# Performance work log

Measured on AMD Instinct MI355X. Metric: run time of the kernel, lower is better.

Reference implementation:

```python
"""One inference step of a hybrid decoder trunk: parallel GLA + S5 branches merged by
per-channel sigmoid gates, wrapped in a macaron pair of half-step SwiGLU FFNs, with
16 learned meta tokens prepended to prompt sequences.

Per layer (pre-RMSNorm everywhere, plain residual adds):
  h = h + 0.5 * SwiGLU_1(RMSNorm(h))
  u = RMSNorm(h); z = u @ w_in   (single combined projection, columns split into
      GLA q | k | v | output-gate r | gate low-rank | S5 input | branch gate GLA | branch gate S5)
  GLA branch: chunked gated linear attention (4 heads, dk=128, dv=256, low-rank
      data-dependent forget gate), per-head RMSNorm, * silu(r), project to D_MODEL
  S5 branch: 64 channel groups of 16, each driving a 64-dim complex diagonal state
      (ZOH discretisation, associative scan), y = Re(C h) + D u, gelu, GLU -> D_MODEL
  h = h + (sigmoid(gate_gla) * gla + sigmoid(gate_s5) * s5) @ w_out
  h = h + 0.5 * SwiGLU_2(RMSNorm(h))
Final RMSNorm.

Inputs:
  x_prompt (BATCH, SEQ, D_MODEL), x_sample (DEC_BATCH, DEC_SEQ, D_MODEL)
  state_gla   (DEPTH, DEC_BATCH, GLA_HEADS, GLA_DK, GLA_DV)
  state_s5_re (DEPTH, DEC_BATCH, S5_GROUPS, S5_STATE)
  state_s5_im (DEPTH, DEC_BATCH, S5_GROUPS, S5_STATE)
  weights (per-layer ones with a leading DEPTH axis)
Returns the tuple
  (y_prompt        (BATCH, SEQ, D_MODEL),
   y_sample        (DEC_BATCH, DEC_SEQ, D_MODEL),
   gla_prompt      (DEPTH, BATCH, GLA_HEADS, GLA_DK, GLA_DV),
   s5_re_prompt    (DEPTH, BATCH, S5_GROUPS, S5_STATE),
   s5_im_prompt    (DEPTH, BATCH, S5_GROUPS, S5_STATE),
   gla_sample      (DEPTH, DEC_BATCH, GLA_HEADS, GLA_DK, GLA_DV),
   s5_re_sample    (DEPTH, DEC_BATCH, S5_GROUPS, S5_STATE),
   s5_im_sample    (DEPTH, DEC_BATCH, S5_GROUPS, S5_STATE))
"""
import math
import jax, jax.numpy as jnp
from jax import lax

D_MODEL = 1024
BATCH = 8
SEQ = 2048
DEPTH = 1
DEC_BATCH = 128
DEC_SEQ = 4

N_META = 16
D_FF = 2816
GLA_HEADS = 4
GLA_DK = D_MODEL // (2 * GLA_HEADS)
GLA_DV = D_MODEL // GLA_HEADS
GLA_GATE_RANK = 16
GLA_GATE_TAU = 16.0
GLA_CHUNK = 64
S5_WIDTH = D_MODEL
S5_GROUP = 16
S5_GROUPS = S5_WIDTH // S5_GROUP
S5_STATE = 64
EPS = 1e-6
IN_SPLITS = (GLA_HEADS * GLA_DK, GLA_HEADS * GLA_DK, GLA_HEADS * GLA_DV, GLA_HEADS * GLA_DV,
             GLA_GATE_RANK, S5_WIDTH, D_MODEL, D_MODEL)
IN_COLS = sum(IN_SPLITS)


F32 = jnp.float32


def _rmsnorm(x, gain):
    x32 = x.astype(F32)
    y = x32 * lax.rsqrt(jnp.mean(x32 * x32, axis=-1, keepdims=True) + EPS)
    return (y * gain.astype(F32)).astype(x.dtype)


def _swiglu(x, w_gate, w_up, w_down):
    return (jax.nn.silu(x @ w_gate) * (x @ w_up)) @ w_down


def _gla_chunked(q, k, v, g, s0, chunk):
    """q,k,g: (B,H,L,dk); v: (B,H,L,dv); s0: (B,H,dk,dv); g = log forget gate.
    Exact chunked form of S_t = diag(exp g_t) S_{t-1} + k_t^T v_t, o_t = q_t S_t."""
    bsz, nh, L, dk = q.shape
    dv = v.shape[-1]
    n = L // chunk
    q = q.reshape(bsz, nh, n, chunk, dk)
    k = k.reshape(bsz, nh, n, chunk, dk)
    v = v.reshape(bsz, nh, n, chunk, dv)
    g = g.reshape(bsz, nh, n, chunk, dk)
    b = jnp.cumsum(g, axis=3)
    b_last = b[:, :, :, -1:, :]
    qe = q * jnp.exp(b)
    ke = k * jnp.exp(-b)
    kd = k * jnp.exp(b_last - b)
    mask = jnp.tril(jnp.ones((chunk, chunk), dtype=bool))
    scores = jnp.einsum('bhncd,bhnsd->bhncs', qe, ke)
    o_intra = jnp.einsum('bhncs,bhnse->bhnce', jnp.where(mask, scores, 0.0), v)
    chunk_kv = jnp.einsum('bhnsd,bhnse->bhnde', kd, v)
    decay = jnp.exp(b_last[:, :, :, 0, :])

    def step(s, inp):
        dec, kv = inp
        return dec[..., None] * s + kv, s

    s_final, s_in = lax.scan(step, s0, (jnp.moveaxis(decay, 2, 0), jnp.moveaxis(chunk_kv, 2, 0)))
    s_in = jnp.moveaxis(s_in, 0, 2)
    o_inter = jnp.einsum('bhncd,bhnde->bhnce', qe, s_in)
    return (o_intra + o_inter).reshape(bsz, nh, L, dv), s_final


def _lin_comb(left, right):
    a1, b1 = left
    a2, b2 = right
    return a1 * a2, a2 * b1 + b2


def _s5(u, s_re, s_im, p):
    """u: (B,L,S5_WIDTH); state (B,G,P) as re/im. Returns y (B,L,S5_WIDTH) f32 and last state."""
    bsz, L, _ = u.shape
    uc = u.astype(F32).reshape(bsz, L, S5_GROUPS, S5_GROUP)
    lam = lax.complex(p["s5_a_re"].astype(F32), p["s5_a_im"].astype(F32))
    dt = jnp.exp(p["s5_log_dt"].astype(F32))[:, None]
    a_bar = jnp.exp(lam * dt)
    b_bar = ((a_bar - 1.0) / lam)[:, :, None] * lax.complex(p["s5_b_re"].astype(F32), p["s5_b_im"].astype(F32))
    c = lax.complex(p["s5_c_re"].astype(F32), p["s5_c_im"].astype(F32))
    bu = jnp.einsum('blgc,gpc->blgp', uc.astype(jnp.complex64), b_bar)
    h0 = lax.complex(s_re.astype(F32), s_im.astype(F32))
    bu = bu.at[:, 0].add(a_bar * h0)
    a_seq = jnp.broadcast_to(a_bar, bu.shape)
    _, hs = lax.associative_scan(_lin_comb, (a_seq, bu), axis=1)
    y = jnp.real(jnp.einsum('gcp,blgp->blgc', c, hs)) + p["s5_d"].astype(F32) * uc
    return y.reshape(bsz, L, S5_WIDTH), hs[:, -1]


def _layer(h, s_gla, s5_re, s5_im, segments, p):
    bsz, L, _ = h.shape
    dt = h.dtype
    h = h + 0.5 * _swiglu(_rmsnorm(h, p["norm_ffn1"]), p["ffn1_w_gate"], p["ffn1_w_up"], p["ffn1_w_down"])
    u = _rmsnorm(h, p["norm_mix"])
    z = u @ p["w_in"]
    offsets = []
    acc = 0
    for w in IN_SPLITS[:-1]:
        acc += w
        offsets.append(acc)
    q, k, v, r, g_lr, u_s5, gate_a, gate_b = jnp.split(z, offsets, axis=-1)

    g = jax.nn.log_sigmoid((g_lr @ p["gla_w_gate_up"] + p["gla_b_gate"]).astype(F32)) / GLA_GATE_TAU

    def heads(x, d):
        return x.reshape(bsz, L, GLA_HEADS, d).transpose(0, 2, 1, 3).astype(F32)

    qh = heads(q, GLA_DK) * (GLA_DK ** -0.5)
    kh = heads(k, GLA_DK)
    vh = heads(v, GLA_DV)
    gh = heads(g, GLA_DK)
    s = s_gla.astype(F32)
    outs = []
    start = 0
    for seg_len, chunk in segments:
        sl = slice(start, start + seg_len)
        o_seg, s = _gla_chunked(qh[:, :, sl], kh[:, :, sl], vh[:, :, sl], gh[:, :, sl], s, chunk)
        outs.append(o_seg)
        start += seg_len
    o = jnp.concatenate(outs, axis=2)
    o = o * lax.rsqrt(jnp.mean(o * o, axis=-1, keepdims=True) + EPS)
    o = o.transpose(0, 2, 1, 3).reshape(bsz, L, GLA_HEADS * GLA_DV) * p["gla_norm"].astype(F32)
    gla_out = (o.astype(dt) * jax.nn.silu(r)) @ p["gla_w_out"]

    y5, h5_last = _s5(u_s5, s5_re, s5_im, p)
    y5 = jax.nn.gelu(y5).astype(dt)
    s5_out = (y5 @ p["s5_w_glu_a"]) * jax.nn.sigmoid(y5 @ p["s5_w_glu_b"])

    merged = jax.nn.sigmoid(gate_a) * gla_out + jax.nn.sigmoid(gate_b) * s5_out
    h = h + merged @ p["w_out"]
    h = h + 0.5 * _swiglu(_rmsnorm(h, p["norm_ffn2"]), p["ffn2_w_gate"], p["ffn2_w_up"], p["ffn2_w_down"])
    return (h, s.astype(s_gla.dtype), jnp.real(h5_last).astype(s5_re.dtype),
            jnp.imag(h5_last).astype(s5_im.dtype))


def setup_inputs(seed: int = 0) -> dict:
    key = jax.random.key(seed)
    ks = iter(jax.random.split(key, 48))

    def nrm(shape, scale):
        return jax.random.normal(next(ks), shape, F32) * scale

    def gain(shape):
        return 1.0 + nrm(shape, 0.01)

    Dp = DEPTH
    d = {}
    d["x_prompt"] = nrm((BATCH, SEQ, D_MODEL), 1.0)
    d["x_sample"] = nrm((DEC_BATCH, DEC_SEQ, D_MODEL), 1.0)
    d["state_gla"] = nrm((Dp, DEC_BATCH, GLA_HEADS, GLA_DK, GLA_DV), 0.5)
    d["state_s5_re"] = nrm((Dp, DEC_BATCH, S5_GROUPS, S5_STATE), 0.1)
    d["state_s5_im"] = nrm((Dp, DEC_BATCH, S5_GROUPS, S5_STATE), 0.1)
    d["meta_tokens"] = nrm((N_META, D_MODEL), 1.0)
    d["norm_ffn1"] = gain((Dp, D_MODEL))
    d["ffn1_w_gate"] = nrm((Dp, D_MODEL, D_FF), D_MODEL ** -0.5)
    d["ffn1_w_up"] = nrm((Dp, D_MODEL, D_FF), D_MODEL ** -0.5)
    d["ffn1_w_down"] = nrm((Dp, D_FF, D_MODEL), D_FF ** -0.5)
    d["norm_mix"] = gain((Dp, D_MODEL))
    d["w_in"] = nrm((Dp, D_MODEL, IN_COLS), D_MODEL ** -0.5)
    d["gla_w_gate_up"] = nrm((Dp, GLA_GATE_RANK, GLA_HEADS * GLA_DK), GLA_GATE_RANK ** -0.5)
    d["gla_b_gate"] = nrm((Dp, GLA_HEADS * GLA_DK), 0.1)
    d["gla_norm"] = gain((Dp, GLA_HEADS * GLA_DV))
    d["gla_w_out"] = nrm((Dp, GLA_HEADS * GLA_DV, D_MODEL), (GLA_HEADS * GLA_DV) ** -0.5)
    d["s5_a_re"] = -0.5 + nrm((Dp, S5_GROUPS, S5_STATE), 0.01)
    d["s5_a_im"] = jnp.pi * jnp.arange(S5_STATE, dtype=F32) + nrm((Dp, S5_GROUPS, S5_STATE), 0.01)
    d["s5_log_dt"] = jax.random.uniform(next(ks), (Dp, S5_GROUPS), F32,
                                        minval=math.log(0.001), maxval=math.log(0.1))
    d["s5_b_re"] = nrm((Dp, S5_GROUPS, S5_STATE, S5_GROUP), (2 * S5_GROUP) ** -0.5)
    d["s5_b_im"] = nrm((Dp, S5_GROUPS, S5_STATE, S5_GROUP), (2 * S5_GROUP) ** -0.5)
    d["s5_c_re"] = nrm((Dp, S5_GROUPS, S5_GROUP, S5_STATE), (2 * S5_STATE) ** -0.5)
    d["s5_c_im"] = nrm((Dp, S5_GROUPS, S5_GROUP, S5_STATE), (2 * S5_STATE) ** -0.5)
    d["s5_d"] = nrm((Dp, S5_GROUPS, S5_GROUP), 1.0)
    d["s5_w_glu_a"] = nrm((Dp, S5_WIDTH, D_MODEL), S5_WIDTH ** -0.5)
    d["s5_w_glu_b"] = nrm((Dp, S5_WIDTH, D_MODEL), S5_WIDTH ** -0.5)
    d["w_out"] = nrm((Dp, D_MODEL, D_MODEL), D_MODEL ** -0.5)
    d["norm_ffn2"] = gain((Dp, D_MODEL))
    d["ffn2_w_gate"] = nrm((Dp, D_MODEL, D_FF), D_MODEL ** -0.5)
    d["ffn2_w_up"] = nrm((Dp, D_MODEL, D_FF), D_MODEL ** -0.5)
    d["ffn2_w_down"] = nrm((Dp, D_FF, D_MODEL), D_FF ** -0.5)
    d["norm_final"] = gain((D_MODEL,))
    return d


def reference(x_prompt, x_sample, state_gla, state_s5_re, state_s5_im, meta_tokens,
              norm_ffn1, ffn1_w_gate, ffn1_w_up, ffn1_w_down, norm_mix, w_in,
              gla_w_gate_up, gla_b_gate, gla_norm, gla_w_out,
              s5_a_re, s5_a_im, s5_log_dt, s5_b_re, s5_b_im, s5_c_re, s5_c_im, s5_d,
              s5_w_glu_a, s5_w_glu_b, w_out, norm_ffn2, ffn2_w_gate, ffn2_w_up, ffn2_w_down,
              norm_final):
    layer_params = dict(
        norm_ffn1=norm_ffn1, ffn1_w_gate=ffn1_w_gate, ffn1_w_up=ffn1_w_up, ffn1_w_down=ffn1_w_down,
        norm_mix=norm_mix, w_in=w_in, gla_w_gate_up=gla_w_gate_up, gla_b_gate=gla_b_gate,
        gla_norm=gla_norm, gla_w_out=gla_w_out, s5_a_re=s5_a_re, s5_a_im=s5_a_im,
        s5_log_dt=s5_log_dt, s5_b_re=s5_b_re, s5_b_im=s5_b_im, s5_c_re=s5_c_re, s5_c_im=s5_c_im,
        s5_d=s5_d, s5_w_glu_a=s5_w_glu_a, s5_w_glu_b=s5_w_glu_b, w_out=w_out,
        norm_ffn2=norm_ffn2, ffn2_w_gate=ffn2_w_gate, ffn2_w_up=ffn2_w_up, ffn2_w_down=ffn2_w_down)
    bsz = x_prompt.shape[0]
    dt = x_prompt.dtype
    meta = jnp.broadcast_to(meta_tokens.astype(dt)[None], (bsz, N_META, D_MODEL))
    h_p = jnp.concatenate([meta, x_prompt], axis=1)
    h_s = x_sample
    prompt_segments = ((N_META, N_META), (SEQ, GLA_CHUNK))
    sample_segments = ((DEC_SEQ, DEC_SEQ),)
    gla_p, re_p, im_p, gla_s, re_s, im_s = [], [], [], [], [], []
    for layer in range(DEPTH):
        p = {name: w[layer] for name, w in layer_params.items()}
        zero_gla = jnp.zeros((bsz, GLA_HEADS, GLA_DK, GLA_DV), state_gla.dtype)
        zero_s5 = jnp.zeros((bsz, S5_GROUPS, S5_STATE), state_s5_re.dtype)
        h_p, sg, sr, si = _layer(h_p, zero_gla, zero_s5, zero_s5, prompt_segments, p)
        gla_p.append(sg); re_p.append(sr); im_p.append(si)
        h_s, sg, sr, si = _layer(h_s, state_gla[layer], state_s5_re[layer], state_s5_im[layer],
                                 sample_segments, p)
        gla_s.append(sg); re_s.append(sr); im_s.append(si)
    y_prompt = _rmsnorm(h_p[:, N_META:], norm_final)
    y_sample = _rmsnorm(h_s, norm_final)
    return (y_prompt, y_sample, jnp.stack(gla_p), jnp.stack(re_p), jnp.stack(im_p),
            jnp.stack(gla_s), jnp.stack(re_s), jnp.stack(im_s))
```

## Files before the change

kernel.hip:

```cpp
#include <hip/hip_runtime.h>
#include <cstdio>
#include <cstdint>

#define LAS __attribute__((address_space(3)))
#define GAS __attribute__((address_space(1)))
typedef unsigned short bf16_t;
typedef short bf16x8 __attribute__((ext_vector_type(8)));
typedef float f32x2 __attribute__((ext_vector_type(2)));
typedef float f32x4 __attribute__((ext_vector_type(4)));
typedef float f32x16 __attribute__((ext_vector_type(16)));
typedef unsigned u32x2 __attribute__((ext_vector_type(2)));
typedef unsigned u32x4 __attribute__((ext_vector_type(4)));
typedef GAS unsigned gu32;

#ifndef MK_PER_PHASE
#define MK_PER_PHASE 0
#endif

constexpr int D = 1024, FF = 2816, NBATCH = 8, SEQ = 2048, DECB = 128, DECS = 4, NMETA = 16;
constexpr int NH = 4, DK = 128, DV = 256, GRANK = 16, S5G = 64, S5C = 16, S5P = 64;
constexpr int R_PROMPT = NBATCH * SEQ;
constexpr int R_SAMPLE = DECB * DECS;
constexpr int R_TOK = R_PROMPT + R_SAMPLE;
constexpr int R_META = R_TOK;
constexpr int R_ALL = R_TOK + NMETA;
constexpr int R_PAD = 17152;
constexpr int ZC = 4096, ZQ = 0, ZK = 512, ZV = 1024, ZR = 2048, ZU = 3072;
constexpr int NWIN = 6400;
constexpr float EPS = 1e-6f;
constexpr size_t O_YP = 0, O_YS = 16777216, O_GLAP = 17301504, O_S5RP = 18350080, O_S5IP = 18382848, O_GLAS = 18415616, O_S5RS = 35192832, O_S5IS = 35717120, O_END = 36241408;
constexpr size_t WS_CTL = 0, CTL_ZERO_BYTES = 65536;
constexpr size_t WS_SSQ = 65536;
constexpr size_t WS_GLR = WS_SSQ + (size_t)R_PAD * 16 * 4;
constexpr size_t WS_ABAR = WS_GLR + (size_t)R_ALL * 16 * 4;
constexpr size_t WS_BBAR = WS_ABAR + 64 * 64 * 2 * 4;
constexpr size_t WS_W = 2883584;
constexpr size_t WS_WT1 = WS_W, WS_WD1 = WS_WT1 + (size_t)5632 * 1024 * 2, WS_WIN = WS_WD1 + (size_t)1024 * 2816 * 2, WS_WGO = WS_WIN + (size_t)NWIN * 1024 * 2,
                 WS_WGLU = WS_WGO + (size_t)1024 * 1024 * 2, WS_WO = WS_WGLU + (size_t)2048 * 1024 * 2, WS_WT2 = WS_WO + (size_t)1024 * 1024 * 2, WS_WD2 = WS_WT2 + (size_t)5632 * 1024 * 2;
constexpr size_t WS_REGA = WS_WD2 + (size_t)1024 * 2816 * 2;
constexpr size_t WS_REGB = WS_REGA + (size_t)R_ALL * ZC * 2;
constexpr size_t WS_END = WS_REGB + (size_t)R_TOK * 2048 * 2;
static_assert(WS_BBAR + 64 * 64 * 32 * 4 <= WS_W, "small tables");
static_assert((size_t)R_PAD * FF * 2 <= (size_t)R_ALL * ZC * 2, "HID fits REGA");
static_assert(WS_END <= 268435456, "workspace map must fit 256 MiB");
constexpr int CW_BAR = 4096;
constexpr int LDS_BYTES = 147456, MISC_OFF = 143360;

#define LDS_WAIT() asm volatile("s_waitcnt lgkmcnt(0)" ::: "memory")
#define VM_WAIT() asm volatile("s_waitcnt vmcnt(0)" ::: "memory")
__device__ __forceinline__ unsigned f2bf(float f) { unsigned u = __builtin_bit_cast(unsigned, f); return (u + 0x7fffu + ((u >> 16) & 1u)) >> 16; }
__device__ __forceinline__ unsigned pk2(float lo, float hi) { return f2bf(lo) | (f2bf(hi) << 16); }
__device__ __forceinline__ float bf2f(unsigned short h) { return __builtin_bit_cast(float, (unsigned)h << 16); }
__device__ __forceinline__ float bflo(unsigned w) { return __builtin_bit_cast(float, w << 16); }
__device__ __forceinline__ float bfhi(unsigned w) { return __builtin_bit_cast(float, w & 0xffff0000u); }
__device__ __forceinline__ float fast_exp(float x) { return __builtin_amdgcn_exp2f(x * 1.44269504089f); }
__device__ __forceinline__ float sigmoidf(float x) { return __builtin_amdgcn_rcpf(1.0f + fast_exp(-x)); }
__device__ __forceinline__ float siluf(float x) { return x * sigmoidf(x); }
__device__ __forceinline__ float gelu_tanh(float x) { const float u = 0.7978845608f * (x + 0.044715f * x * x * x); return x * sigmoidf(2.0f * u); }
__device__ __forceinline__ float wave_sum(float v) {
#pragma unroll
    for (int o = 1; o < 64; o <<= 1) v += __shfl_xor(v, o);
    return v;
}

namespace pg8 {
constexpr int BM = 256, BK = 64, HALF = 128, HTB = HALF * BK * 2, STAGE_BYTES = 8 * HTB, NXCD = 8, WGM = 8;
__host__ __device__ __forceinline__ int lds_byte(int r, int c) { const int st = (r >> 4) * 2 + (c >> 5), rr = r & 15, cc = c & 31, ob = rr * 64 + cc * 2; return st * 1024 + (ob ^ (((ob >> 9) & 1) << 5)); }
__host__ __device__ __forceinline__ void stage_rc(int b, int& R, int& C) { const int st = b / 1024, sb = b % 1024, swz = sb ^ (((sb >> 9) & 1) << 5); R = (st >> 1) * 16 + swz / 64; C = (st & 1) * 32 + (swz % 64) / 2; }
__host__ __device__ __forceinline__ int perm32(int rho) { const int n = rho >> 4, i = rho & 15; return 8 * (i >> 2) + 4 * n + (i & 3); }

struct Unit { int pm, pn; };
struct Gemm { const bf16_t* A; const bf16_t* Bt; int M, N, K, lda; };

struct StaticOrder {
    int nM, nN, nwg, G, c;
    __device__ void init(int M, int N, int G_, int c_) { nM = M / BM; nN = N / BM; nwg = nM * nN; G = G_; c = c_; }
    __device__ bool next(int i, Unit& u) const {
        const long L = (long)i * G + c; if (L >= nwg) return false;
        int wgid = (int)L; { const int q = nwg / NXCD, r = nwg % NXCD, xcd = wgid % NXCD, off = wgid / NXCD; wgid = (xcd < r ? xcd * (q + 1) : r * (q + 1) + (xcd - r) * q) + off; }
        const int nig = WGM * nN, gid = wgid / nig, fm = gid * WGM, gsz = (nM - fm) < WGM ? (nM - fm) : WGM;
        u.pm = fm + ((wgid % nig) % gsz); u.pn = (wgid % nig) / gsz; return true;
    }
};

template <class Epi>
__device__ __forceinline__ void gemm_phase(LAS unsigned char* lds, const Gemm g, const StaticOrder& S, const Epi& E) {
    const int tid = threadIdx.x, wid = __builtin_amdgcn_readfirstlane(tid >> 6), lane = tid & 63, wr = wid >> 2, wc = wid & 3, fr = lane & 15, fq = lane >> 4;
    const int K = g.K, nt = K / BK;
    unsigned voffA[2], voffB[2];
#pragma unroll
    for (int i = 0; i < 2; ++i) { int R, C; stage_rc(tid * 16 + i * 8192, R, C); const int Rb = (R & ~31) + perm32(R & 31);
        voffA[i] = (unsigned)(R * g.lda + C) * 2u; voffB[i] = (unsigned)(Rb * K + C) * 2u; }
    const size_t kstep = (size_t)(BK * 2);
    const size_t hstepA = (size_t)HALF * g.lda * 2, tstepA = 2 * hstepA;
    const size_t hstepB = (size_t)HALF * K * 2, tstepB = 2 * hstepB;
    const unsigned ldsw = (unsigned)wid * 1024u;
    const int aoff = lds_byte(wr * 64 + fr, fq * 8), boff = lds_byte(wc * 32 + fr, fq * 8);
#define PG8_SA(b, h) (((b) * 2 + (h)) * HTB)
#define PG8_SB(b, h) ((4 + (b) * 2 + (h)) * HTB)
#define PG8_STAGE(bufoff, gbase, voff) do { _Pragma("unroll") for (int _i = 0; _i < 2; ++_i) \
        __builtin_amdgcn_global_load_lds((const unsigned*)((const char*)(gbase) + (voff)[_i]), (LAS unsigned*)(lds + (bufoff) + ldsw + _i * 8192), 16, 0, 0); } while (0)
#define PG8_LDA(dst, b, h) do { _Pragma("unroll") for (int m = 0; m < 4; ++m) _Pragma("unroll") for (int k = 0; k < 2; ++k) dst[m][k] = *(const LAS bf16x8*)(lds + PG8_SA(b, h) + aoff + m * 2048 + k * 1024); } while (0)
#define PG8_LDB(dst, b, h) do { _Pragma("unroll") for (int n = 0; n < 2; ++n) _Pragma("unroll") for (int k = 0; k < 2; ++k) dst[n][k] = *(const LAS bf16x8*)(lds + PG8_SB(b, h) + boff + n * 2048 + k * 1024); } while (0)
#define PG8_MMA(ai, bj, At, Bt) do { __builtin_amdgcn_s_setprio(1); _Pragma("unroll") for (int m = 0; m < 4; ++m) _Pragma("unroll") for (int n = 0; n < 2; ++n) _Pragma("unroll") for (int k = 0; k < 2; ++k) \
        acc[ai][bj][m][n] = __builtin_amdgcn_mfma_f32_16x16x32_bf16(Bt[n][k], At[m][k], acc[ai][bj][m][n], 0, 0, 0); __builtin_amdgcn_s_setprio(0); } while (0)
#define PG8_WAIT_V(n) asm volatile("s_waitcnt vmcnt(" #n ")" ::: "memory")
#define PG8_WAIT_L(n) asm volatile("s_waitcnt lgkmcnt(" #n ")" ::: "memory")
#define PG8_BAR __builtin_amdgcn_s_barrier()
#define PG8_SCHED __builtin_amdgcn_sched_barrier(0)
    Unit cur, nxt; int ui = 0;
    if (!S.next(0, cur)) return;
    f32x4 acc[2][2][4][2];
#pragma unroll
    for (int a = 0; a < 2; ++a)
#pragma unroll
        for (int b = 0; b < 2; ++b)
#pragma unroll
            for (int m = 0; m < 4; ++m)
#pragma unroll
                for (int n = 0; n < 2; ++n) acc[a][b][m][n] = (f32x4){0.f, 0.f, 0.f, 0.f};
    bf16x8 At[4][2], B0[2][2], B1[2][2];
    const char* cA = (const char*)g.A + (size_t)cur.pm * tstepA; const char* cB = (const char*)g.Bt + (size_t)cur.pn * tstepB;
    PG8_STAGE(PG8_SB(0, 0), cB, voffB); PG8_STAGE(PG8_SB(0, 1), cB + hstepB, voffB); PG8_STAGE(PG8_SA(0, 0), cA, voffA); PG8_STAGE(PG8_SA(0, 1), cA + hstepA, voffA);
    if (wr == 1) PG8_BAR;
    PG8_WAIT_V(2); PG8_BAR;
    PG8_STAGE(PG8_SB(1, 0), cB + kstep, voffB); PG8_STAGE(PG8_SA(1, 0), cA + kstep, voffA); PG8_STAGE(PG8_SB(1, 1), cB + hstepB + kstep, voffB);
    PG8_WAIT_V(6); PG8_BAR;
    for (;;) {
        const bool has_next = S.next(ui + 1, nxt);
        const char* nA = has_next ? (const char*)g.A + (size_t)nxt.pm * tstepA : cA; const char* nB = has_next ? (const char*)g.Bt + (size_t)nxt.pn * tstepB : cB;
        for (int t = 0; t < nt; t += 2) {
            const bool last = (t == nt - 2);
            const char* a1 = cA + (size_t)(t + 1) * kstep;
            const char* a2 = last ? nA : cA + (size_t)(t + 2) * kstep; const char* b2 = last ? nB : cB + (size_t)(t + 2) * kstep;
            const char* a3 = a2 + kstep; const char* b3 = b2 + kstep;
            PG8_LDB(B0, 0, 0); PG8_LDB(B1, 0, 1); PG8_SCHED; PG8_LDA(At, 0, 0); PG8_STAGE(PG8_SA(1, 1), a1 + hstepA, voffA);
            PG8_WAIT_V(8); PG8_WAIT_L(0); PG8_BAR; PG8_MMA(0, 0, At, B0); PG8_MMA(0, 1, At, B1); PG8_BAR; PG8_SCHED;
            PG8_LDA(At, 0, 1); PG8_STAGE(PG8_SB(0, 0), b2, voffB); PG8_STAGE(PG8_SB(0, 1), b2 + hstepB, voffB); PG8_STAGE(PG8_SA(0, 0), a2, voffA);
            PG8_WAIT_V(8); PG8_WAIT_L(0); PG8_BAR; PG8_MMA(1, 0, At, B0); PG8_MMA(1, 1, At, B1); PG8_BAR; PG8_SCHED;
            PG8_LDB(B0, 1, 0); PG8_LDB(B1, 1, 1); PG8_SCHED; PG8_LDA(At, 1, 0); PG8_STAGE(PG8_SA(0, 1), a2 + hstepA, voffA);
            PG8_WAIT_V(8); PG8_WAIT_L(0); PG8_BAR; PG8_MMA(0, 0, At, B0); PG8_MMA(0, 1, At, B1); PG8_BAR; PG8_SCHED;
            PG8_LDA(At, 1, 1); PG8_STAGE(PG8_SB(1, 0), b3, voffB); PG8_STAGE(PG8_SB(1, 1), b3 + hstepB, voffB); PG8_STAGE(PG8_SA(1, 0), a3, voffA);
            PG8_WAIT_V(8); PG8_WAIT_L(0); PG8_BAR; PG8_MMA(1, 0, At, B0); PG8_MMA(1, 1, At, B1); PG8_BAR; PG8_SCHED;
        }
        if (wr == 0) PG8_BAR;
        E(acc, cur, wr, wc, fr, fq);
        if (!has_next) break;
#pragma unroll
        for (int a = 0; a < 2; ++a)
#pragma unroll
            for (int b = 0; b < 2; ++b)
#pragma unroll
                for (int m = 0; m < 4; ++m)
#pragma unroll
                    for (int n = 0; n < 2; ++n) acc[a][b][m][n] = (f32x4){0.f, 0.f, 0.f, 0.f};
        cur = nxt; cA = nA; cB = nB; ++ui;
        if (wr == 1) PG8_BAR;
    }
    PG8_WAIT_V(0);
    PG8_BAR;
#undef PG8_SA
#undef PG8_SB
#undef PG8_STAGE
#undef PG8_LDA
#undef PG8_LDB
#undef PG8_MMA
#undef PG8_WAIT_V
#undef PG8_WAIT_L
#undef PG8_BAR
#undef PG8_SCHED
}

__device__ __forceinline__ float row_rstd(const float* ssq, int row) {
    const f32x4* p = (const f32x4*)(ssq + (size_t)row * 16); const f32x4 a = p[0], b = p[1], c = p[2], d = p[3];
    const float s = ((a.x + a.y) + (a.z + a.w)) + ((b.x + b.y) + (b.z + b.w)) + ((c.x + c.y) + (c.z + c.w)) + ((d.x + d.y) + (d.z + d.w));
    return __builtin_amdgcn_rsqf(s * (1.0f / 1024.0f) + EPS);
}
struct EpiGU {
    bf16_t* O; int ldo; const float* ssq;
    __device__ __forceinline__ void operator()(const f32x4 (&acc)[2][2][4][2], const Unit& u, int wr, int wc, int fr, int fq) const {
        const int col0 = u.pn * 128 + wc * 32 + 8 * fq;
#pragma unroll
        for (int ai = 0; ai < 2; ++ai)
#pragma unroll
            for (int m = 0; m < 4; ++m) { const int row = u.pm * BM + ai * HALF + wr * 64 + m * 16 + fr; const float rs = row_rstd(ssq, row);
                u32x4 w; unsigned* wp = (unsigned*)&w;
#pragma unroll
                for (int n = 0; n < 2; ++n) { const f32x4 gt = acc[ai][0][m][n] * rs, up = acc[ai][1][m][n] * rs;
                    wp[2 * n] = pk2(siluf(gt[0]) * up[0], siluf(gt[1]) * up[1]); wp[2 * n + 1] = pk2(siluf(gt[2]) * up[2], siluf(gt[3]) * up[3]); }
                *(u32x4*)(O + (size_t)row * ldo + col0) = w; }
    }
};
struct EpiRes {
    int mode;
    const float* xp; const float* xs; const float* meta; float* H; bf16_t* XB; float* ssq; float alpha;
    __device__ __forceinline__ void operator()(const f32x4 (&acc)[2][2][4][2], const Unit& u, int wr, int wc, int fr, int fq) const {
#pragma unroll
        for (int ai = 0; ai < 2; ++ai)
#pragma unroll
            for (int m = 0; m < 4; ++m) { const int row = u.pm * BM + ai * HALF + wr * 64 + m * 16 + fr;
                const float* bp;
                if (mode == 1) bp = H + (size_t)row * D;
                else bp = row < R_PROMPT ? xp + (size_t)row * D : row < R_TOK ? xs + (size_t)(row - R_PROMPT) * D : row < R_ALL ? meta + (size_t)(row - R_TOK) * D : nullptr;
                float ss = 0.f;
#pragma unroll
                for (int bj = 0; bj < 2; ++bj) { const int col = u.pn * BM + bj * HALF + wc * 32 + 8 * fq; f32x4 o[2];
#pragma unroll
                    for (int n = 0; n < 2; ++n) { const f32x4 b = bp ? *(const f32x4*)(bp + col + 4 * n) : (f32x4){0.f, 0.f, 0.f, 0.f}; o[n] = b + acc[ai][bj][m][n] * alpha;
                        if (row < R_TOK) *(f32x4*)(H + (size_t)row * D + col + 4 * n) = o[n];
                        ss += (o[n][0] * o[n][0] + o[n][1] * o[n][1]) + (o[n][2] * o[n][2] + o[n][3] * o[n][3]); }
                    if (XB) { u32x4 w; w.x = pk2(o[0][0], o[0][1]); w.y = pk2(o[0][2], o[0][3]); w.z = pk2(o[1][0], o[1][1]); w.w = pk2(o[1][2], o[1][3]); *(u32x4*)(XB + (size_t)row * D + col) = w; } }
                ss += __shfl_xor(ss, 16); ss += __shfl_xor(ss, 32);
                if (fq == 0) ssq[(size_t)row * 16 + u.pn * 4 + wc] = ss; }
    }
};
struct EpiZ {
    bf16_t* Z; bf16_t* G; float* GLR; const float* ssq;
    __device__ __forceinline__ void operator()(const f32x4 (&acc)[2][2][4][2], const Unit& u, int wr, int wc, int fr, int fq) const {
        const int pn = u.pn;
#pragma unroll
        for (int ai = 0; ai < 2; ++ai)
#pragma unroll
            for (int m = 0; m < 4; ++m) { const int row = u.pm * BM + ai * HALF + wr * 64 + m * 16 + fr; const float rs = row_rstd(ssq, row);
                if (pn == 24) {
                    if (wc == 0 && fq < 2 && row < R_ALL) { *(f32x4*)(GLR + (size_t)row * 16 + 8 * fq) = acc[ai][0][m][0] * rs; *(f32x4*)(GLR + (size_t)row * 16 + 8 * fq + 4) = acc[ai][0][m][1] * rs; }
                    continue; }
#pragma unroll
                for (int bj = 0; bj < 2; ++bj) { f32x4 v0 = acc[ai][bj][m][0] * rs, v1 = acc[ai][bj][m][1] * rs;
                    if (pn < 2) { v0 = v0 * 0.08838834764831845f; v1 = v1 * 0.08838834764831845f; }
                    else if (pn >= 8 && pn < 12) {
#pragma unroll
                        for (int j = 0; j < 4; ++j) { v0[j] = siluf(v0[j]); v1[j] = siluf(v1[j]); } }
                    else if (pn >= 16) {
#pragma unroll
                        for (int j = 0; j < 4; ++j) { v0[j] = sigmoidf(v0[j]); v1[j] = sigmoidf(v1[j]); } }
                    u32x4 w; w.x = pk2(v0[0], v0[1]); w.y = pk2(v0[2], v0[3]); w.z = pk2(v1[0], v1[1]); w.w = pk2(v1[2], v1[3]);
                    const int cc = bj * HALF + wc * 32 + 8 * fq;
                    if (pn < 16) { if (row < R_ALL) *(u32x4*)(Z + (size_t)row * ZC + pn * BM + cc) = w; }
                    else { if (row < R_TOK) *(u32x4*)(G + (size_t)row * 2048 + (pn - 16) * BM + cc) = w; } } }
    }
};
struct EpiGLU {
    const bf16_t* G; bf16_t* TMP;
    __device__ __forceinline__ void operator()(const f32x4 (&acc)[2][2][4][2], const Unit& u, int wr, int wc, int fr, int fq) const {
        const int col0 = u.pn * 128 + wc * 32 + 8 * fq;
#pragma unroll
        for (int ai = 0; ai < 2; ++ai)
#pragma unroll
            for (int m = 0; m < 4; ++m) { const int row = u.pm * BM + ai * HALF + wr * 64 + m * 16 + fr;
                const u32x4 gb = *(const u32x4*)(G + (size_t)row * 2048 + 1024 + col0); const unsigned* gp = (const unsigned*)&gb;
                u32x4 w; unsigned* wp = (unsigned*)&w;
#pragma unroll
                for (int n = 0; n < 2; ++n) { const f32x4 a = acc[ai][0][m][n], b = acc[ai][1][m][n];
                    wp[2 * n] = pk2(a[0] * sigmoidf(b[0]) * bflo(gp[2 * n]), a[1] * sigmoidf(b[1]) * bfhi(gp[2 * n]));
                    wp[2 * n + 1] = pk2(a[2] * sigmoidf(b[2]) * bflo(gp[2 * n + 1]), a[3] * sigmoidf(b[3]) * bfhi(gp[2 * n + 1])); }
                *(u32x4*)(TMP + (size_t)row * ZC + col0) = w; }
    }
};
struct EpiGO {
    const bf16_t* G; const bf16_t* TMP; bf16_t* MG;
    __device__ __forceinline__ void operator()(const f32x4 (&acc)[2][2][4][2], const Unit& u, int wr, int wc, int fr, int fq) const {
#pragma unroll
        for (int ai = 0; ai < 2; ++ai)
#pragma unroll
            for (int m = 0; m < 4; ++m) { const int row = u.pm * BM + ai * HALF + wr * 64 + m * 16 + fr;
#pragma unroll
                for (int bj = 0; bj < 2; ++bj) { const int col = u.pn * BM + bj * HALF + wc * 32 + 8 * fq;
                    const u32x4 ga = *(const u32x4*)(G + (size_t)row * 2048 + col), tp = *(const u32x4*)(TMP + (size_t)row * ZC + col);
                    const unsigned* gp = (const unsigned*)&ga; const unsigned* tpp = (const unsigned*)&tp; u32x4 w; unsigned* wp = (unsigned*)&w;
#pragma unroll
                    for (int n = 0; n < 2; ++n) { const f32x4 a = acc[ai][bj][m][n];
                        wp[2 * n] = pk2(a[0] * bflo(gp[2 * n]) + bflo(tpp[2 * n]), a[1] * bfhi(gp[2 * n]) + bfhi(tpp[2 * n]));
                        wp[2 * n + 1] = pk2(a[2] * bflo(gp[2 * n + 1]) + bflo(tpp[2 * n + 1]), a[3] * bfhi(gp[2 * n + 1]) + bfhi(tpp[2 * n + 1])); }
                    *(u32x4*)(MG + (size_t)row * ZC + col) = w; } }
    }
};
}

#define XB_TMO      128
#define XB_XCNT(j)  (256  + 64 * (j))
#define XB_XSUB(j)  (1280 + 64 * (j))
#define XB_XGEN(j)  (2304 + 64 * (j))
#define XB_TOP      3328
#define XB_TOPGEN   3392
#define XCD_BAR_WORDS 3456
#define XB_SPIN_CAP (1u << 18)
__device__ __forceinline__ unsigned xb_ld(unsigned* p)              { return __hip_atomic_load(p, __ATOMIC_RELAXED, __HIP_MEMORY_SCOPE_AGENT); }
__device__ __forceinline__ unsigned xb_add(unsigned* p, unsigned v) { return __hip_atomic_fetch_add(p, v, __ATOMIC_RELAXED, __HIP_MEMORY_SCOPE_AGENT); }
__device__ __forceinline__ unsigned xb_xcc_id() { return (unsigned)__builtin_amdgcn_s_getreg((3 << 11) | 20) & 0xFu; }
#define XB_SPIN(cond, bar) do { unsigned _sp = 0; while (cond) { __builtin_amdgcn_s_sleep(1); \
    if ((++_sp & 255u) == 0u) { if (xb_ld(&(bar)[XB_TMO])) break; if (_sp > XB_SPIN_CAP) { atomicAdd(&(bar)[XB_TMO], 1u); break; } } } } while (0)
struct XcdBarrier { unsigned* bar; unsigned x; volatile LAS unsigned* st; };
__device__ __forceinline__ XcdBarrier xcd_barrier_post(unsigned* bar, volatile LAS unsigned* st) {
    XcdBarrier b; b.bar = bar; b.x = xb_xcc_id(); b.st = st;
    if (threadIdx.x == 0) (void)xb_add(&bar[XB_XCNT(b.x)], 1u);
    return b;
}
__device__ __forceinline__ void xcd_barrier_complete(unsigned* bar, unsigned x, unsigned& nloc, unsigned& nx) {
    const unsigned G = gridDim.x * gridDim.y * gridDim.z;
    unsigned sum, cnt, mine, sp = 0u;
    for (;;) {
        sum = 0u; cnt = 0u; mine = 0u;
#pragma unroll
        for (unsigned j = 0; j < 16; ++j) { const unsigned c = xb_ld(&bar[XB_XCNT(j)]); sum += c; cnt += (c > 0u) ? 1u : 0u; mine = (j == x) ? c : mine; }
        if (sum == G) break;
        __builtin_amdgcn_s_sleep(1);
        if ((++sp & 255u) == 0u) { if (xb_ld(&bar[XB_TMO])) break; if (sp > XB_SPIN_CAP) { atomicAdd(&bar[XB_TMO], 1u); break; } }
    }
    nloc = mine > 0u ? mine : 1u; nx = cnt > 0u ? cnt : 1u;
}
__device__ __forceinline__ void xcd_barrier(const XcdBarrier& b) {
    asm volatile("s_waitcnt vmcnt(0)" ::: "memory");
    __syncthreads();
    if (threadIdx.x == 0) {
        unsigned* bar = b.bar;
        __builtin_amdgcn_s_waitcnt(0);
        unsigned nloc = b.st[0], nx = b.st[1];
        if (nloc == 0u) { xcd_barrier_complete(bar, b.x, nloc, nx); b.st[0] = nloc; b.st[1] = nx; }
        const unsigned old = xb_add(&bar[XB_XSUB(b.x)], 1u);
        const unsigned gen = old / nloc;
        if (old + 1u == (gen + 1u) * nloc) {
            __builtin_amdgcn_fence(__ATOMIC_RELEASE, "agent");
            asm volatile("s_waitcnt vmcnt(0)" ::: "memory");
            const unsigned og = xb_add(&bar[XB_TOP], 1u);
            const unsigned tg = og / nx;
            if (og + 1u == (tg + 1u) * nx) xb_add(&bar[XB_TOPGEN], 1u);
            else XB_SPIN(xb_ld(&bar[XB_TOPGEN]) == tg, bar);
            __builtin_amdgcn_fence(__ATOMIC_ACQUIRE, "agent");
            xb_add(&bar[XB_XGEN(b.x)], 1u);
            asm volatile("s_waitcnt vmcnt(0)" ::: "memory");
        } else {
            XB_SPIN(xb_ld(&bar[XB_XGEN(b.x)]) == gen, bar);
            __builtin_amdgcn_fence(__ATOMIC_ACQUIRE, "agent");
            asm volatile("s_waitcnt vmcnt(0)" ::: "memory");
        }
    }
    __syncthreads();
}

struct Args {
    const float* in[32]; float* out; unsigned char* ws; int ph_lo, ph_hi;
};
struct Frame {
    LAS unsigned char* lds; int tid, lane, wave, G, bid;
    const float* const* in;
    float* out; unsigned char* ws;
    float* H;
    bf16_t* XB;
    bf16_t* XB2;
    bf16_t* HID;
    bf16_t* Z;
    bf16_t* GT;
    float* SSQ; float* GLR; float* ABAR; float* BBAR;
};
enum { I_XP = 0, I_XS, I_SGLA, I_S5RE, I_S5IM, I_META, I_NFFN1, I_F1G, I_F1U, I_F1D, I_NMIX, I_WIN, I_GUP, I_GB, I_GNORM, I_GWO, I_ARE, I_AIM, I_LOGDT, I_BRE, I_BIM, I_CRE, I_CIM, I_S5D,
       I_GLUA, I_GLUB, I_WOUT, I_NFFN2, I_F2G, I_F2U, I_F2D, I_NFINAL };

__device__ __forceinline__ void conv_block(const float* W, int ldw, int c0, int nvalid, const float* gain, bf16_t* dst, int K, int n0, int k0, LAS float* scr, int lane) {
    const int cl = lane & 31;
#pragma unroll 8
    for (int i = 0; i < 32; ++i) { const int kk = 2 * i + (lane >> 5); float v = 0.f;
        if (cl < nvalid) { v = W[(size_t)(k0 + kk) * ldw + c0 + cl]; if (gain) v *= gain[k0 + kk]; }
        scr[kk * 33 + cl] = v; }
    LDS_WAIT(); asm volatile("" ::: "memory");
    const int c = lane & 7;
#pragma unroll
    for (int j = 0; j < 4; ++j) { const int n = (lane >> 3) + 8 * j; const LAS float* s = scr + (8 * c) * 33 + n;
        u32x4 o; o.x = pk2(s[0 * 33], s[1 * 33]); o.y = pk2(s[2 * 33], s[3 * 33]); o.z = pk2(s[4 * 33], s[5 * 33]); o.w = pk2(s[6 * 33], s[7 * 33]);
        *(u32x4*)(dst + (size_t)(n0 + n) * K + k0 + 8 * c) = o; }
    LDS_WAIT(); asm volatile("" ::: "memory");
}
__device__ __forceinline__ double dexp(double x) {
    const double n = __builtin_rint(x * 1.4426950408889634); const double f = x - n * 0.6931471805599453094;
    double t = 1.0, s = 1.0;
#pragma unroll
    for (int i = 1; i <= 16; ++i) { t = t * f / (double)i; s += t; }
    const long long bits = (long long)(1023 + (int)n) << 52; return s * __builtin_bit_cast(double, bits);
}
__device__ __forceinline__ void dsincos(double x, double& sn, double& cs) {
    const double k = __builtin_rint(x * 0.6366197723675814); const double r = (x - k * 1.5707963267948966) - k * 6.123233995736766e-17;
    const double r2 = r * r; double ts = r, ss = r, tc = 1.0, sc = 1.0;
#pragma unroll
    for (int i = 1; i <= 9; ++i) { ts = -ts * r2 / (double)((2 * i) * (2 * i + 1)); ss += ts; tc = -tc * r2 / (double)((2 * i - 1) * (2 * i)); sc += tc; }
    const int q = ((int)k) & 3;
    sn = (q == 0) ? ss : (q == 1) ? sc : (q == 2) ? -ss : -sc;
    cs = (q == 0) ? sc : (q == 1) ? -ss : (q == 2) ? -sc : ss;
}
__device__ __forceinline__ void p0_prologue(Frame& F) {
    LAS float* scr = (LAS float*)(F.lds + F.wave * 16384);
    const int gw = F.bid * 8 + F.wave, NGW = F.G * 8;
    const float* const* in = F.in;
    bf16_t* WT1 = (bf16_t*)(F.ws + WS_WT1); bf16_t* WD1 = (bf16_t*)(F.ws + WS_WD1); bf16_t* WIN = (bf16_t*)(F.ws + WS_WIN); bf16_t* WGO = (bf16_t*)(F.ws + WS_WGO);
    bf16_t* WGLU = (bf16_t*)(F.ws + WS_WGLU); bf16_t* WO = (bf16_t*)(F.ws + WS_WO); bf16_t* WT2 = (bf16_t*)(F.ws + WS_WT2); bf16_t* WD2 = (bf16_t*)(F.ws + WS_WD2);
    constexpr int I_GU = 16 * 176, I_DN = 44 * 32, I_IN = 16 * 200, I_SQ = 16 * 32, I_GL = 16 * 64;
    constexpr int NITEMS = 2 * I_GU + 2 * I_DN + I_IN + 2 * I_SQ + I_GL;
    for (int it = gw; it < NITEMS; it += NGW) {
        int r = it;
        if (r < 2 * I_GU) {
            const int second = r >= I_GU; if (second) r -= I_GU;
            const int nb = r % 176, kb = r / 176, n0 = 32 * nb, t = n0 >> 8, bj = (n0 >> 7) & 1, j = n0 & 127;
            const float* W = in[second ? (bj ? I_F2U : I_F2G) : (bj ? I_F1U : I_F1G)];
            conv_block(W, FF, 128 * t + j, 32, in[second ? I_NFFN2 : I_NFFN1], second ? WT2 : WT1, D, n0, 64 * kb, scr, F.lane); continue; }
        r -= 2 * I_GU;
        if (r < 2 * I_DN) { const int second = r >= I_DN; if (second) r -= I_DN; const int nb = r % 32, kb = r / 32;
            conv_block(in[second ? I_F2D : I_F1D], D, 32 * nb, 32, nullptr, second ? WD2 : WD1, FF, 32 * nb, 64 * kb, scr, F.lane); continue; }
        r -= 2 * I_DN;
        if (r < I_IN) { const int nb = r % 200, kb = r / 200, n0 = 32 * nb; int c0, nv;
            if (n0 < 3072) { c0 = n0; nv = 32; } else if (n0 < 6144) { c0 = n0 + 16; nv = 32; } else if (n0 == 6144) { c0 = 3072; nv = 16; } else { c0 = 0; nv = 0; }
            conv_block(in[I_WIN], 6160, c0, nv, in[I_NMIX], WIN, D, n0, 64 * kb, scr, F.lane); continue; }
        r -= I_IN;
        if (r < I_SQ) { const int nb = r % 32, kb = r / 32; conv_block(in[I_GWO], D, 32 * nb, 32, in[I_GNORM], WGO, D, 32 * nb, 64 * kb, scr, F.lane); continue; }
        r -= I_SQ;
        if (r < I_SQ) { const int nb = r % 32, kb = r / 32; conv_block(in[I_WOUT], D, 32 * nb, 32, nullptr, WO, D, 32 * nb, 64 * kb, scr, F.lane); continue; }
        r -= I_SQ;
        { const int nb = r % 64, kb = r / 64, n0 = 32 * nb, t = n0 >> 8, bj = (n0 >> 7) & 1, j = n0 & 127;
          conv_block(in[bj ? I_GLUB : I_GLUA], D, 128 * t + j, 32, nullptr, WGLU, D, n0, 64 * kb, scr, F.lane); }
    }
    for (int m = gw; m < R_PAD; m += NGW) {
        const float* xr = m < R_PROMPT ? in[I_XP] + (size_t)m * D : m < R_TOK ? in[I_XS] + (size_t)(m - R_PROMPT) * D : m < R_ALL ? in[I_META] + (size_t)(m - R_TOK) * D : nullptr;
        f32x4 v[4]; float s = 0.f;
#pragma unroll
        for (int j = 0; j < 4; ++j) { v[j] = xr ? ((const f32x4*)xr)[F.lane + 64 * j] : (f32x4){0.f, 0.f, 0.f, 0.f}; s += (v[j].x * v[j].x + v[j].y * v[j].y) + (v[j].z * v[j].z + v[j].w * v[j].w); }
        s = wave_sum(s);
        u32x2* o8 = (u32x2*)(F.XB + (size_t)m * D) + F.lane;
#pragma unroll
        for (int j = 0; j < 4; ++j) { u32x2 w; w.x = pk2(v[j].x, v[j].y); w.y = pk2(v[j].z, v[j].w); o8[64 * j] = w; }
        if (F.lane < 16) F.SSQ[(size_t)m * 16 + F.lane] = F.lane == 0 ? s : 0.f;
    }
    for (int i = F.bid * 512 + F.tid; i < S5G * S5P; i += F.G * 512) {
        const int g = i >> 6;
        const double lre = (double)in[I_ARE][i], lim = (double)in[I_AIM][i], dt = dexp((double)in[I_LOGDT][g]);
        double sn, cs; dsincos(lim * dt, sn, cs); const double mag = dexp(lre * dt);
        const double are = mag * cs, aim = mag * sn;
        F.ABAR[2 * i] = (float)are; F.ABAR[2 * i + 1] = (float)aim;
        const double nr = are - 1.0, ni = aim, den = lre * lre + lim * lim;
        const double cr = (nr * lre + ni * lim) / den, cim = (ni * lre - nr * lim) / den;
        for (int c = 0; c < S5C; ++c) { const double br = (double)in[I_BRE][(size_t)i * S5C + c], bi = (double)in[I_BIM][(size_t)i * S5C + c];
            F.BBAR[(size_t)i * 32 + c] = (float)(cr * br - cim * bi); F.BBAR[(size_t)i * 32 + 16 + c] = (float)(cr * bi + cim * br); }
    }
}

__device__ __forceinline__ void p10_final(Frame& F) {
    const int gw = F.bid * 8 + F.wave, NGW = F.G * 8;
    const f32x4* gp = (const f32x4*)F.in[I_NFINAL];
    for (int m = gw; m < R_TOK; m += NGW) {
        const float rs = pg8::row_rstd(F.SSQ, m);
        f32x4* xr = (f32x4*)(F.H + (size_t)m * D);
#pragma unroll
        for (int j = 0; j < 4; ++j) { const f32x4 v = xr[F.lane + 64 * j]; xr[F.lane + 64 * j] = v * rs * gp[F.lane + 64 * j]; }
    }
}

#define MFMA32(a, b, c) __builtin_amdgcn_mfma_f32_32x32x16_bf16((a), (b), (c), 0, 0, 0)
#define MFMA16(a, b, c) __builtin_amdgcn_mfma_f32_16x16x32_bf16((a), (b), (c), 0, 0, 0)
__device__ __forceinline__ float log_sigmoid(float x) { return fminf(x, 0.f) - __logf(1.0f + __expf(-fabsf(x))); }
__device__ __forceinline__ int crow(int r, int hh) { return (r & 3) + 8 * (r >> 2) + 4 * hh; }

constexpr int GL_GLR = 0, GL_TOT = 4096, GL_DEC = 6144, GL_QE = 8192, GL_KE = 25600, GL_KDT = 43008, GL_VT = 61440, GL_P = 98304, GL_OT = 107520, GL_END = 141312;
constexpr int QROW = 272, SROW = 144, OROW = 528;
static_assert(GL_END <= MISC_OFF, "GLA LDS map");
__device__ __forceinline__ void gla_prompt_unit(Frame& F, int b, int h) {
    LAS unsigned char* lds = F.lds;
    const int tid = F.tid, lane = F.lane, w = F.wave, l31 = lane & 31, hh = lane >> 5;
    const int d = tid & 127, tq = __builtin_amdgcn_readfirstlane(tid >> 7);
    const float* Wup = F.in[I_GUP]; const float* bgate = F.in[I_GB];
    float wup[16];
#pragma unroll
    for (int j = 0; j < 16; ++j) wup[j] = Wup[j * 512 + h * 128 + d];
    const float bg = bgate[h * 128 + d];
    f32x16 S[4];
#pragma unroll
    for (int i = 0; i < 4; ++i)
#pragma unroll
        for (int r = 0; r < 16; ++r) S[i][r] = 0.f;
    for (int ci = 0; ci <= 32; ++ci) {
        const int row0 = ci == 0 ? R_META : b * SEQ + (ci - 1) * 64, nvalid = ci == 0 ? NMETA : 64;
        { const int t = tid >> 3, j2 = (tid & 7) * 2; f32x2 v = (f32x2){0.f, 0.f}; if (t < nvalid) v = *(const f32x2*)(F.GLR + (size_t)(row0 + t) * 16 + j2);
          *(LAS f32x2*)(lds + GL_GLR + (t * 16 + j2) * 4) = v; }
        unsigned qk[16];
#pragma unroll
        for (int i = 0; i < 16; ++i) { const int t = 16 * tq + i; const bool ok = t < nvalid; const bf16_t* zr = F.Z + (size_t)(row0 + (ok ? t : 0)) * ZC + h * 128 + d;
            const unsigned v = (unsigned)zr[ZQ] | ((unsigned)zr[ZK] << 16); qk[i] = ok ? v : 0u; }
        u32x4 rr[4];
        { const int t = tid >> 3; const bool ok = (ci > 0); const u32x4* rp = (const u32x4*)(F.Z + (size_t)(row0 + (ok ? t : 0)) * ZC + ZR + h * 256 + 32 * (tid & 7));
#pragma unroll
          for (int i = 0; i < 4; ++i) rr[i] = rp[i]; }
        {
          const int e = tid & 255, sh = __builtin_amdgcn_readfirstlane(tid >> 8);
#pragma unroll
          for (int c4 = 0; c4 < 4; ++c4) { unsigned pw[4];
#pragma unroll
              for (int i2 = 0; i2 < 4; ++i2) { const int s0 = 32 * sh + 8 * c4 + 2 * i2; const bool ok0 = s0 < nvalid, ok1 = s0 + 1 < nvalid;
                  const bf16_t* vp = F.Z + ZV + h * 256 + e;
                  const unsigned v0 = vp[(size_t)(row0 + (ok0 ? s0 : 0)) * ZC], v1 = vp[(size_t)(row0 + (ok1 ? s0 + 1 : 0)) * ZC];
                  pw[i2] = (ok0 ? v0 : 0u) | ((ok1 ? v1 : 0u) << 16); }
              *(LAS u32x4*)(lds + GL_VT + e * SROW + (32 * sh + 8 * c4) * 2) = (u32x4){pw[0], pw[1], pw[2], pw[3]}; } }
        __syncthreads();
        float bl[16]; float run = 0.f;
#pragma unroll
        for (int i = 0; i < 16; ++i) { const int t = 16 * tq + i; float x = bg;
#pragma unroll
            for (int j4 = 0; j4 < 4; ++j4) { const f32x4 gv = *(const LAS f32x4*)(lds + GL_GLR + (t * 16 + 4 * j4) * 4);
                x += gv[0] * wup[4 * j4] + gv[1] * wup[4 * j4 + 1] + gv[2] * wup[4 * j4 + 2] + gv[3] * wup[4 * j4 + 3]; }
            const float gval = t < nvalid ? log_sigmoid(x) * (1.0f / 16.0f) : 0.f; run += gval; bl[i] = run; }
        *(LAS float*)(lds + GL_TOT + (tq * 128 + d) * 4) = run;
        __syncthreads();
        float offs = 0.f, blast = 0.f;
#pragma unroll
        for (int q = 0; q < 4; ++q) { const float v = *(const LAS float*)(lds + GL_TOT + (q * 128 + d) * 4); blast += v; if (q < tq) offs += v; }
        { unsigned kd[8];
#pragma unroll
          for (int i = 0; i < 16; i += 2) { float kdv[2];
#pragma unroll
              for (int u2 = 0; u2 < 2; ++u2) { const int t = 16 * tq + i + u2; const float bt = offs + bl[i + u2]; const float q = bflo(qk[i + u2]), k = bfhi(qk[i + u2]);
                  const float qe = q * __expf(bt), ke = k * __expf(-bt); kdv[u2] = k * __expf(blast - bt);
                  *(LAS unsigned short*)(lds + GL_QE + t * QROW + d * 2) = (unsigned short)f2bf(qe);
                  *(LAS unsigned short*)(lds + GL_KE + t * QROW + d * 2) = (unsigned short)f2bf(ke); }
              kd[i >> 1] = pk2(kdv[0], kdv[1]); }
          *(LAS u32x4*)(lds + GL_KDT + d * SROW + (16 * tq) * 2) = (u32x4){kd[0], kd[1], kd[2], kd[3]};
          *(LAS u32x4*)(lds + GL_KDT + d * SROW + (16 * tq + 8) * 2) = (u32x4){kd[4], kd[5], kd[6], kd[7]};
          if (tq == 0) *(LAS float*)(lds + GL_DEC + d * 4) = __expf(blast); }
        __syncthreads();
        if (w < 4) { const int tr = w >> 1, sc = w & 1; f32x16 sa;
#pragma unroll
            for (int r = 0; r < 16; ++r) sa[r] = 0.f;
            if (sc <= tr) {
#pragma unroll
                for (int ks = 0; ks < 8; ++ks) { const bf16x8 a = *(const LAS bf16x8*)(lds + GL_QE + (32 * tr + l31) * QROW + (16 * ks + 8 * hh) * 2);
                    const bf16x8 bb = *(const LAS bf16x8*)(lds + GL_KE + (32 * sc + l31) * QROW + (16 * ks + 8 * hh) * 2); sa = MFMA32(a, bb, sa); } }
#pragma unroll
            for (int r = 0; r < 16; ++r) { const int t = 32 * tr + crow(r, hh), s = 32 * sc + l31; const float v = (s <= t) ? sa[r] : 0.f;
                *(LAS unsigned short*)(lds + GL_P + t * SROW + s * 2) = (unsigned short)f2bf(v); } }
        __syncthreads();
        { bf16x8 vt[4];
#pragma unroll
          for (int ks = 0; ks < 4; ++ks) vt[ks] = *(const LAS bf16x8*)(lds + GL_VT + (32 * w + l31) * SROW + (16 * ks + 8 * hh) * 2);
          f32x16 oa[2];
#pragma unroll
          for (int tr = 0; tr < 2; ++tr) {
#pragma unroll
              for (int r = 0; r < 16; ++r) oa[tr][r] = 0.f;
#pragma unroll
              for (int ks = 0; ks < 4; ++ks) { if (tr == 0 && ks >= 2) continue;
                  const bf16x8 a = *(const LAS bf16x8*)(lds + GL_P + (32 * tr + l31) * SROW + (16 * ks + 8 * hh) * 2); oa[tr] = MFMA32(a, vt[ks], oa[tr]); } }
#pragma unroll
          for (int dr = 0; dr < 4; ++dr)
#pragma unroll
              for (int s2 = 0; s2 < 2; ++s2) { u32x4 bw; bw.x = pk2(S[dr][8 * s2 + 0], S[dr][8 * s2 + 1]); bw.y = pk2(S[dr][8 * s2 + 2], S[dr][8 * s2 + 3]);
                  bw.z = pk2(S[dr][8 * s2 + 4], S[dr][8 * s2 + 5]); bw.w = pk2(S[dr][8 * s2 + 6], S[dr][8 * s2 + 7]); const bf16x8 bfrag = __builtin_bit_cast(bf16x8, bw);
#pragma unroll
                  for (int tr = 0; tr < 2; ++tr) { const int dcol = 32 * dr + 16 * s2 + 4 * hh;
                      const u32x2 a0 = *(const LAS u32x2*)(lds + GL_QE + (32 * tr + l31) * QROW + dcol * 2), a1 = *(const LAS u32x2*)(lds + GL_QE + (32 * tr + l31) * QROW + (dcol + 8) * 2);
                      const bf16x8 a = __builtin_bit_cast(bf16x8, (u32x4){a0.x, a0.y, a1.x, a1.y}); oa[tr] = MFMA32(a, bfrag, oa[tr]); } }
#pragma unroll
          for (int dr = 0; dr < 4; ++dr) {
#pragma unroll
              for (int g4 = 0; g4 < 4; ++g4) { const f32x4 dc = *(const LAS f32x4*)(lds + GL_DEC + (32 * dr + 8 * g4 + 4 * hh) * 4);
#pragma unroll
                  for (int q = 0; q < 4; ++q) S[dr][4 * g4 + q] *= dc[q]; }
#pragma unroll
              for (int ks = 0; ks < 4; ++ks) { const bf16x8 a = *(const LAS bf16x8*)(lds + GL_KDT + (32 * dr + l31) * SROW + (16 * ks + 8 * hh) * 2); S[dr] = MFMA32(a, vt[ks], S[dr]); } }
          if (ci > 0) {
#pragma unroll
              for (int tr = 0; tr < 2; ++tr)
#pragma unroll
                  for (int r = 0; r < 16; ++r) *(LAS unsigned short*)(lds + GL_OT + (32 * tr + crow(r, hh)) * OROW + (32 * w + l31) * 2) = (unsigned short)f2bf(oa[tr][r]); } }
        __syncthreads();
        if (ci > 0) { const int t = tid >> 3, j8 = tid & 7; float ov[32]; float ss = 0.f;
#pragma unroll
            for (int i = 0; i < 4; ++i) { const u32x4 ow = *(const LAS u32x4*)(lds + GL_OT + t * OROW + (32 * j8 + 8 * i) * 2); const unsigned* op = (const unsigned*)&ow;
#pragma unroll
                for (int q = 0; q < 4; ++q) { const float a = bflo(op[q]), c = bfhi(op[q]); ov[8 * i + 2 * q] = a; ov[8 * i + 2 * q + 1] = c; ss += a * a + c * c; } }
            ss += __shfl_xor(ss, 1); ss += __shfl_xor(ss, 2); ss += __shfl_xor(ss, 4);
            const float rs = __builtin_amdgcn_rsqf(ss * (1.0f / 256.0f) + EPS);
            u32x4* op = (u32x4*)(F.Z + (size_t)(row0 + t) * ZC + ZR + h * 256 + 32 * j8);
#pragma unroll
            for (int i = 0; i < 4; ++i) { const unsigned* rp = (const unsigned*)&rr[i]; u32x4 ww; unsigned* wp = (unsigned*)&ww;
#pragma unroll
                for (int q = 0; q < 4; ++q) wp[q] = pk2(ov[8 * i + 2 * q] * rs * bflo(rp[q]), ov[8 * i + 2 * q + 1] * rs * bfhi(rp[q]));
                op[i] = ww; } }
    }
    float* gs = F.out + O_GLAP + ((size_t)(b * NH + h) * DK) * DV;
#pragma unroll
    for (int dr = 0; dr < 4; ++dr)
#pragma unroll
        for (int r = 0; r < 16; ++r) gs[(size_t)(32 * dr + crow(r, hh)) * DV + 32 * w + l31] = S[dr][r];
    __syncthreads();
}

constexpr int S5_HROW = 272, S5_HGRP = 32 * S5_HROW, S5_HBUF = 4 * S5_HGRP;
static_assert(2 * S5_HBUF <= MISC_OFF, "S5 LDS map");
__device__ __forceinline__ bf16x8 split_hi(const float (&x)[8], float (&rem)[8]) {
    unsigned w[4];
#pragma unroll
    for (int i = 0; i < 4; ++i) { const unsigned a = f2bf(x[2 * i]), c = f2bf(x[2 * i + 1]); rem[2 * i] = x[2 * i] - bflo(a); rem[2 * i + 1] = x[2 * i + 1] - bflo(c); w[i] = a | (c << 16); }
    return __builtin_bit_cast(bf16x8, (u32x4){w[0], w[1], w[2], w[3]});
}
__device__ __forceinline__ bf16x8 pack8(const float (&x)[8]) { return __builtin_bit_cast(bf16x8, (u32x4){pk2(x[0], x[1]), pk2(x[2], x[3]), pk2(x[4], x[5]), pk2(x[6], x[7])}); }
__device__ __forceinline__ void s5_prompt_unit(Frame& F, int b, int gq) {
    LAS unsigned char* lds = F.lds;
    const int lane = F.lane, w = F.wave, gi = w >> 1, pc = w & 1, g = 4 * gq + gi, l31 = lane & 31, hh = lane >> 5, p = 32 * pc + l31;
    const float are = F.ABAR[2 * (g * 64 + p)], aim = F.ABAR[2 * (g * 64 + p) + 1];
    bf16x8 brh, brl, bih, bil;
    { float x[8], rem[8];
#pragma unroll
      for (int j = 0; j < 8; ++j) x[j] = F.BBAR[(size_t)(g * 64 + p) * 32 + 8 * hh + j];
      brh = split_hi(x, rem); brl = pack8(rem);
#pragma unroll
      for (int j = 0; j < 8; ++j) x[j] = F.BBAR[(size_t)(g * 64 + p) * 32 + 16 + 8 * hh + j];
      bih = split_hi(x, rem); bil = pack8(rem); }
    bf16x8 cfr[4];
    { const int c = lane & 15, kq = lane >> 4;
#pragma unroll
      for (int ks = 0; ks < 4; ++ks) { float x[8]; const int p0 = 32 * ks + 8 * kq;
#pragma unroll
          for (int j = 0; j < 8; ++j) { const int pp = p0 + j; x[j] = pp < 64 ? F.in[I_CRE][(size_t)(g * 16 + c) * 64 + pp] : -F.in[I_CIM][(size_t)(g * 16 + c) * 64 + (pp - 64)]; }
          cfr[ks] = pack8(x); } }
    const float dco = F.in[I_S5D][g * 16 + (lane & 15)];
    float car = 0.f, cai = 0.f;
    for (int ci = 0; ci <= 64; ++ci) {
        const int row0 = ci == 0 ? R_META : b * SEQ + (ci - 1) * 32, nvalid = ci == 0 ? NMETA : 32;
        bf16x8 a = (bf16x8){0, 0, 0, 0, 0, 0, 0, 0};
        if (l31 < nvalid) a = *(const bf16x8*)(F.Z + (size_t)(row0 + l31) * ZC + ZU + 16 * g + 8 * hh);
        f32x16 hr, hi;
#pragma unroll
        for (int r = 0; r < 16; ++r) { hr[r] = 0.f; hi[r] = 0.f; }
        hr = MFMA32(a, brh, hr); hr = MFMA32(a, brl, hr); hi = MFMA32(a, bih, hi); hi = MFMA32(a, bil, hi);
#pragma unroll
        for (int j = 0; j < 4; ++j) { if (8 * j < nvalid) {
#pragma unroll
            for (int ph = 0; ph < 2; ++ph) { float cr = car, cim = cai;
#pragma unroll
                for (int q = 0; q < 4; ++q) { const int r = 4 * j + q; const float nr = are * cr - aim * cim + hr[r], ni = are * cim + aim * cr + hi[r];
                    hr[r] = (hh == ph) ? nr : hr[r]; hi[r] = (hh == ph) ? ni : hi[r]; cr = nr; cim = ni; }
                car = __shfl_xor(cr, 32); cai = __shfl_xor(cim, 32); } } }
        LAS unsigned char* hb = lds + (ci & 1) * S5_HBUF + gi * S5_HGRP;
#pragma unroll
        for (int r = 0; r < 16; ++r) { const int t = crow(r, hh);
            *(LAS unsigned short*)(hb + t * S5_HROW + p * 2) = (unsigned short)f2bf(hr[r]); *(LAS unsigned short*)(hb + t * S5_HROW + (64 + p) * 2) = (unsigned short)f2bf(hi[r]); }
        __syncthreads();
        if (ci > 0) { f32x4 y = (f32x4){0.f, 0.f, 0.f, 0.f}; const int c = lane & 15, kq = lane >> 4;
#pragma unroll
            for (int ks = 0; ks < 4; ++ks) { const bf16x8 af = *(const LAS bf16x8*)(hb + (16 * pc + c) * S5_HROW + (32 * ks + 8 * kq) * 2); y = MFMA16(af, cfr[ks], y); }
#pragma unroll
            for (int i = 0; i < 4; ++i) { bf16_t* zp = F.Z + (size_t)(row0 + 16 * pc + 4 * kq + i) * ZC + ZU + 16 * g + c; const float u = bf2f(*zp); *zp = (bf16_t)f2bf(gelu_tanh(y[i] + dco * u)); } }
    }
    if (hh == 0) { F.out[O_S5RP + (size_t)(b * S5G + g) * S5P + p] = car; F.out[O_S5IP + (size_t)(b * S5G + g) * S5P + p] = cai; }
    __syncthreads();
}

constexpr int GS_QE = 0, GS_KE = 2048, GS_KD = 4096, GS_DEC = 6144, GS_A = 6656, GS_V = 6784, GS_OP = 10880, GS_RED = 43648;
__device__ __forceinline__ void gla_sample_unit(Frame& F, int bs, int h) {
    LAS unsigned char* lds = F.lds; const int tid = F.tid, lane = F.lane, w = F.wave;
    const int row0 = R_PROMPT + bs * DECS;
    LAS float* QE = (LAS float*)(lds + GS_QE); LAS float* KE = (LAS float*)(lds + GS_KE); LAS float* KD = (LAS float*)(lds + GS_KD); LAS float* DEC = (LAS float*)(lds + GS_DEC);
    LAS float* AS = (LAS float*)(lds + GS_A); LAS float* VS = (LAS float*)(lds + GS_V); LAS float* OP = (LAS float*)(lds + GS_OP); LAS float* RED = (LAS float*)(lds + GS_RED);
    if (tid < 128) { const int d = tid; float bsum = 0.f, bt[4], q[4], k[4];
#pragma unroll
        for (int t = 0; t < 4; ++t) { float x = F.in[I_GB][h * 128 + d];
#pragma unroll
            for (int j = 0; j < 16; ++j) x += F.GLR[(size_t)(row0 + t) * 16 + j] * F.in[I_GUP][j * 512 + h * 128 + d];
            bsum += log_sigmoid(x) * (1.0f / 16.0f); bt[t] = bsum;
            q[t] = bf2f(F.Z[(size_t)(row0 + t) * ZC + ZQ + h * 128 + d]); k[t] = bf2f(F.Z[(size_t)(row0 + t) * ZC + ZK + h * 128 + d]); }
#pragma unroll
        for (int t = 0; t < 4; ++t) { QE[t * 128 + d] = q[t] * __expf(bt[t]); KE[t * 128 + d] = k[t] * __expf(-bt[t]); KD[t * 128 + d] = k[t] * __expf(bsum - bt[t]); }
        DEC[d] = __expf(bsum); }
    for (int i = tid; i < 4 * 256; i += 512) VS[i] = bf2f(F.Z[(size_t)(row0 + (i >> 8)) * ZC + ZV + h * 256 + (i & 255)]);
    __syncthreads();
    if (tid < 16) { const int t = tid >> 2, s = tid & 3; float a = 0.f; if (s <= t) { for (int d = 0; d < 128; ++d) a += QE[t * 128 + d] * KE[s * 128 + d]; } AS[tid] = a; }
    const float* s0 = F.in[I_SGLA] + ((size_t)(bs * NH + h) * DK) * DV; float* s1 = F.out + O_GLAS + ((size_t)(bs * NH + h) * DK) * DV;
    f32x4 v4[4], op[4];
#pragma unroll
    for (int t = 0; t < 4; ++t) { v4[t] = *(const LAS f32x4*)(VS + t * 256 + 4 * lane); op[t] = (f32x4){0.f, 0.f, 0.f, 0.f}; }
#pragma unroll 4
    for (int i = 0; i < 16; ++i) { const int d = 16 * w + i; const f32x4 s = *(const f32x4*)(s0 + (size_t)d * DV + 4 * lane); f32x4 sn = s * DEC[d];
#pragma unroll
        for (int t = 0; t < 4; ++t) { op[t] += s * QE[t * 128 + d]; sn += v4[t] * KD[t * 128 + d]; }
        *(f32x4*)(s1 + (size_t)d * DV + 4 * lane) = sn; }
#pragma unroll
    for (int t = 0; t < 4; ++t) *(LAS f32x4*)(OP + (w * 4 + t) * 256 + 4 * lane) = op[t];
    __syncthreads();
    { const int t = tid >> 7, e = 2 * (tid & 127); float o0 = 0.f, o1 = 0.f;
#pragma unroll
      for (int ww = 0; ww < 8; ++ww) { const f32x2 pv = *(const LAS f32x2*)(OP + (ww * 4 + t) * 256 + e); o0 += pv.x; o1 += pv.y; }
#pragma unroll
      for (int s = 0; s < 4; ++s) { const float a = AS[t * 4 + s]; o0 += a * VS[s * 256 + e]; o1 += a * VS[s * 256 + e + 1]; }
      float ss = wave_sum(o0 * o0 + o1 * o1);
      if (lane == 0) RED[w] = ss;
      __syncthreads();
      ss = RED[2 * t] + RED[2 * t + 1];
      const float rs = __builtin_amdgcn_rsqf(ss * (1.0f / 256.0f) + EPS);
      unsigned* zp = (unsigned*)(F.Z + (size_t)(row0 + t) * ZC + ZR + h * 256 + e); const unsigned rw = *zp;
      *zp = pk2(o0 * rs * bflo(rw), o1 * rs * bfhi(rw)); }
    __syncthreads();
}

__device__ __forceinline__ void s5_sample_unit(Frame& F, int bs) {
    LAS unsigned char* lds = F.lds; const int lane = F.lane, w = F.wave; const int row0 = R_PROMPT + bs * DECS;
    LAS float* US = (LAS float*)(lds + w * 4096);
    LAS float* HS = (LAS float*)(lds + w * 4096 + 256);
    for (int gg = 0; gg < 8; ++gg) { const int g = 8 * w + gg, p = lane;
        { const int t = lane >> 4, c = lane & 15; US[lane] = bf2f(F.Z[(size_t)(row0 + t) * ZC + ZU + 16 * g + c]); }
        const float are = F.ABAR[2 * (g * 64 + p)], aim = F.ABAR[2 * (g * 64 + p) + 1];
        float bre[16], bim[16];
#pragma unroll
        for (int c4 = 0; c4 < 4; ++c4) { const f32x4 x = *(const f32x4*)(F.BBAR + (size_t)(g * 64 + p) * 32 + 4 * c4), y = *(const f32x4*)(F.BBAR + (size_t)(g * 64 + p) * 32 + 16 + 4 * c4);
#pragma unroll
            for (int q = 0; q < 4; ++q) { bre[4 * c4 + q] = x[q]; bim[4 * c4 + q] = y[q]; } }
        float hr = F.in[I_S5RE][(size_t)(bs * S5G + g) * S5P + p], hi = F.in[I_S5IM][(size_t)(bs * S5G + g) * S5P + p];
        LDS_WAIT(); asm volatile("" ::: "memory");
#pragma unroll
        for (int t = 0; t < 4; ++t) { float ur = 0.f, ui = 0.f;
#pragma unroll
            for (int c = 0; c < 16; ++c) { const float u = US[t * 16 + c]; ur += bre[c] * u; ui += bim[c] * u; }
            const float nr = are * hr - aim * hi + ur, ni = are * hi + aim * hr + ui; hr = nr; hi = ni; HS[t * 128 + p] = hr; HS[t * 128 + 64 + p] = hi; }
        F.out[O_S5RS + (size_t)(bs * S5G + g) * S5P + p] = hr; F.out[O_S5IS + (size_t)(bs * S5G + g) * S5P + p] = hi;
        LDS_WAIT(); asm volatile("" ::: "memory");
        { const int t = lane >> 4, c = lane & 15; const float* cre = F.in[I_CRE] + (size_t)(g * 16 + c) * 64; const float* cim = F.in[I_CIM] + (size_t)(g * 16 + c) * 64; float y = 0.f;
#pragma unroll 4
          for (int p4 = 0; p4 < 16; ++p4) { const f32x4 a = *(const f32x4*)(cre + 4 * p4), bq = *(const f32x4*)(cim + 4 * p4);
              const f32x4 xr = *(const LAS f32x4*)(HS + t * 128 + 4 * p4), xi = *(const LAS f32x4*)(HS + t * 128 + 64 + 4 * p4);
              y += (a[0] * xr[0] + a[1] * xr[1] + a[2] * xr[2] + a[3] * xr[3]) - (bq[0] * xi[0] + bq[1] * xi[1] + bq[2] * xi[2] + bq[3] * xi[3]); }
          y += F.in[I_S5D][g * 16 + c] * US[lane];
          F.Z[(size_t)(row0 + t) * ZC + ZU + 16 * g + c] = (bf16_t)f2bf(gelu_tanh(y)); }
        LDS_WAIT(); asm volatile("" ::: "memory");
    }
}

__device__ __forceinline__ void p4_mixers(Frame& F) {
    const int bid = F.bid, G = F.G;
#ifndef P4M
#define P4M 15
#endif
    if (bid < 32) { if (P4M & 1) gla_prompt_unit(F, bid >> 2, bid & 3); }
    else if (bid < 160) { if (P4M & 2) s5_prompt_unit(F, (bid - 32) >> 4, (bid - 32) & 15); }
    else { const int nb = G - 160;
        for (int u = bid - 160; u < 640; u += nb) { if (u < 512) { if (P4M & 4) gla_sample_unit(F, u >> 2, u & 3); } else { if (P4M & 8) s5_sample_unit(F, u - 512); } } }
}

constexpr int N_PHASES = 11;
__global__ void __launch_bounds__(512, 2) mk_fwd(Args args) {
    extern __shared__ __attribute__((aligned(16))) unsigned char lds_raw[];
    Frame F;
    F.lds = (LAS unsigned char*)lds_raw;
    F.tid = threadIdx.x; F.lane = F.tid & 63; F.wave = __builtin_amdgcn_readfirstlane(F.tid >> 6); F.G = gridDim.x; F.bid = blockIdx.x;
    F.in = args.in; F.out = args.out; F.ws = args.ws;
    F.H = args.out; F.XB = (bf16_t*)(args.out + O_GLAS); F.XB2 = (bf16_t*)(args.ws + WS_REGB); F.HID = (bf16_t*)(args.ws + WS_REGA); F.Z = (bf16_t*)(args.ws + WS_REGA); F.GT = (bf16_t*)(args.ws + WS_REGB);
    F.SSQ = (float*)(args.ws + WS_SSQ); F.GLR = (float*)(args.ws + WS_GLR); F.ABAR = (float*)(args.ws + WS_ABAR); F.BBAR = (float*)(args.ws + WS_BBAR);
    volatile LAS unsigned* MISC = (volatile LAS unsigned*)(F.lds + MISC_OFF);
    for (int u = F.tid; u < (LDS_BYTES - MISC_OFF) / 4; u += 512) MISC[u] = 0u;
    __syncthreads();
    XcdBarrier bar; bar.bar = (unsigned*)(args.ws + WS_CTL) + CW_BAR; bar.x = 0; bar.st = nullptr;
    const int lo = args.ph_lo, hi = args.ph_hi;
    if (hi - lo > 1) bar = xcd_barrier_post((unsigned*)(args.ws + WS_CTL) + CW_BAR, MISC + 8);
#ifndef PHM
#define PHM 0x7ff
#endif
#define IN(k) (((PHM >> (k)) & 1) && lo <= (k) && (k) < hi)
#define SEAM(k) do { if (IN(k) && IN((k) + 1)) xcd_barrier(bar); } while (0)
    const bf16_t* WT1 = (const bf16_t*)(args.ws + WS_WT1); const bf16_t* WD1 = (const bf16_t*)(args.ws + WS_WD1); const bf16_t* WIN = (const bf16_t*)(args.ws + WS_WIN); const bf16_t* WGO = (const bf16_t*)(args.ws + WS_WGO);
    const bf16_t* WGLU = (const bf16_t*)(args.ws + WS_WGLU); const bf16_t* WO = (const bf16_t*)(args.ws + WS_WO); const bf16_t* WT2 = (const bf16_t*)(args.ws + WS_WT2); const bf16_t* WD2 = (const bf16_t*)(args.ws + WS_WD2);

    if (IN(0)) { p0_prologue(F); } SEAM(0);
    if (IN(1)) {
        pg8::Gemm g{F.XB, WT1, R_PAD, 5632, D, D}; pg8::StaticOrder S; S.init(R_PAD, 5632, F.G, F.bid);
        pg8::EpiGU E{F.HID, FF, F.SSQ}; pg8::gemm_phase(F.lds, g, S, E); } SEAM(1);
    if (IN(2)) {
        pg8::Gemm g{F.HID, WD1, R_PAD, D, FF, FF}; pg8::StaticOrder S; S.init(R_PAD, D, F.G, F.bid);
        pg8::EpiRes E{0, F.in[I_XP], F.in[I_XS], F.in[I_META], F.H, F.XB, F.SSQ, 0.5f}; pg8::gemm_phase(F.lds, g, S, E); } SEAM(2);
    if (IN(3)) {
        pg8::Gemm g{F.XB, WIN, R_PAD, NWIN, D, D}; pg8::StaticOrder S; S.init(R_PAD, NWIN, F.G, F.bid);
        pg8::EpiZ E{F.Z, F.GT, F.GLR, F.SSQ}; pg8::gemm_phase(F.lds, g, S, E); } SEAM(3);
    if (IN(4)) { p4_mixers(F); } SEAM(4);
    if (IN(5)) {
        pg8::Gemm g{F.Z + ZU, WGLU, R_TOK, 2048, D, ZC}; pg8::StaticOrder S; S.init(R_TOK, 2048, F.G, F.bid);
        pg8::EpiGLU E{F.GT, F.Z}; pg8::gemm_phase(F.lds, g, S, E); } SEAM(5);
    if (IN(6)) {
        pg8::Gemm g{F.Z + ZR, WGO, R_TOK, D, D, ZC}; pg8::StaticOrder S; S.init(R_TOK, D, F.G, F.bid);
        pg8::EpiGO E{F.GT, F.Z, F.Z + 1024}; pg8::gemm_phase(F.lds, g, S, E); } SEAM(6);
    if (IN(7)) {
        pg8::Gemm g{F.Z + 1024, WO, R_TOK, D, D, ZC}; pg8::StaticOrder S; S.init(R_TOK, D, F.G, F.bid);
        pg8::EpiRes E{1, nullptr, nullptr, nullptr, F.H, F.XB2, F.SSQ, 1.0f}; pg8::gemm_phase(F.lds, g, S, E); } SEAM(7);
    if (IN(8)) {
        pg8::Gemm g{F.XB2, WT2, R_TOK, 5632, D, D}; pg8::StaticOrder S; S.init(R_TOK, 5632, F.G, F.bid);
        pg8::EpiGU E{F.HID, FF, F.SSQ}; pg8::gemm_phase(F.lds, g, S, E); } SEAM(8);
    if (IN(9)) {
        pg8::Gemm g{F.HID, WD2, R_TOK, D, FF, FF}; pg8::StaticOrder S; S.init(R_TOK, D, F.G, F.bid);
        pg8::EpiRes E{1, nullptr, nullptr, nullptr, F.H, nullptr, F.SSQ, 0.5f}; pg8::gemm_phase(F.lds, g, S, E); } SEAM(9);
    if (IN(10)) { p10_final(F); }
#undef IN
#undef SEAM
}

extern "C" void kernel_launch(void* const* d_in, const int* in_sizes, int n_in, void* d_out, int out_size, void* d_ws, size_t ws_size, hipStream_t stream) {
    static int grid = 0;
    if (grid == 0) {
        if (n_in != 32 || (size_t)out_size != O_END || ws_size < WS_END) { fprintf(stderr, "kernel_launch: unexpected shapes: n_in %d out %d ws %zu (need %zu)\n", n_in, out_size, ws_size, (size_t)WS_END); grid = -1; return; }
        int dev = 0, cus = 0, per_cu = 0;
        if (hipGetDevice(&dev) != hipSuccess || hipDeviceGetAttribute(&cus, hipDeviceAttributeMultiprocessorCount, dev) != hipSuccess) { grid = -1; return; }
        if (hipFuncSetAttribute((const void*)mk_fwd, hipFuncAttributeMaxDynamicSharedMemorySize, LDS_BYTES) != hipSuccess) { fprintf(stderr, "kernel_launch: hipFuncSetAttribute failed\n"); grid = -1; return; }
        if (hipOccupancyMaxActiveBlocksPerMultiprocessor(&per_cu, (const void*)mk_fwd, 512, LDS_BYTES) != hipSuccess || per_cu < 1) { fprintf(stderr, "kernel_launch: occupancy query says %d\n", per_cu); per_cu = 1; }
        (void)hipGetLastError();
        grid = cus;
    }
    if (grid < 0) return;
    (void)hipMemsetAsync((char*)d_ws + WS_CTL, 0, CTL_ZERO_BYTES, stream);
    Args a{};
    for (int i = 0; i < 32; ++i) a.in[i] = (const float*)d_in[i];
    a.out = (float*)d_out; a.ws = (unsigned char*)d_ws;
#if MK_PER_PHASE
    for (int p = 0; p < N_PHASES; ++p) { a.ph_lo = p; a.ph_hi = p + 1; hipLaunchKernelGGL(mk_fwd, dim3(grid), dim3(512), LDS_BYTES, stream, a); }
#else
    a.ph_lo = 0; a.ph_hi = N_PHASES;
    void* kargs[] = {&a};
    hipError_t e = hipLaunchCooperativeKernel((const void*)mk_fwd, dim3(grid), dim3(512), kargs, LDS_BYTES, stream);
    if (e != hipSuccess) fprintf(stderr, "kernel_launch: cooperative launch failed: %s (grid %d)\n", hipGetErrorString(e), grid);
#endif
}
```

Before: 1.996 ms.

## Split GLA prompt into parallel chunk prep phase and pipelined sequential scan

The per-chunk GLA work (gate cumsum, q/k decay scaling, intra-chunk causal QK^T, k-decay transpose) moves out of the 32-block sequential loop into a separate phase that spreads 1024 chunk units plus 4 meta-token units across the whole grid. Results go to a dead FFN1 weight region and back into Z in swizzled layouts. The sequential unit then only carries the state recurrence and output, double-buffering chunk inputs via global_load_lds. This shortens the critical serial path in the mixer phase, at the cost of an extra grid barrier and extra global traffic. Debug macros for repeating phases are also added.

```diff
diff --git a/kernel.hip b/kernel.hip
--- a/kernel.hip
+++ b/kernel.hip
@@ -456,135 +456,184 @@
 __device__ __forceinline__ float log_sigmoid(float x) { return fminf(x, 0.f) - __logf(1.0f + __expf(-fabsf(x))); }
 __device__ __forceinline__ int crow(int r, int hh) { return (r & 3) + 8 * (r >> 2) + 4 * hh; }
 
-constexpr int GL_GLR = 0, GL_TOT = 4096, GL_DEC = 6144, GL_QE = 8192, GL_KE = 25600, GL_KDT = 43008, GL_VT = 61440, GL_P = 98304, GL_OT = 107520, GL_END = 141312;
+constexpr int GL_GLR = 0, GL_TOT = 4096, GL_QE = 8192, GL_KE = 25600, GL_P = 43008;
 constexpr int QROW = 272, SROW = 144, OROW = 528;
-static_assert(GL_END <= MISC_OFF, "GLA LDS map");
-__device__ __forceinline__ void gla_prompt_unit(Frame& F, int b, int h) {
+constexpr size_t SC_P = WS_WT1, SC_DEC = SC_P + (size_t)1024 * 8192, SC_SMETA = SC_DEC + (size_t)1024 * 512 + 4096, SC_END = SC_SMETA + (size_t)4 * 128 * 256 * 4;
+static_assert(SC_END <= WS_WIN, "GLA scratch must fit the dead FFN1 weight region");
+__device__ __forceinline__ void gla_prep_unit(Frame& F, int b, int h, int c) {
     LAS unsigned char* lds = F.lds;
     const int tid = F.tid, lane = F.lane, w = F.wave, l31 = lane & 31, hh = lane >> 5;
     const int d = tid & 127, tq = __builtin_amdgcn_readfirstlane(tid >> 7);
-    const float* Wup = F.in[I_GUP]; const float* bgate = F.in[I_GB];
+    const int row0 = b * SEQ + 64 * c, cidx = (b * NH + h) * 32 + c;
+    unsigned char* zq = (unsigned char*)(F.Z + (size_t)row0 * ZC + ZQ + h * 128);
+    unsigned char* zk = (unsigned char*)(F.Z + (size_t)row0 * ZC + ZK + h * 128);
+    unsigned char* zv = (unsigned char*)(F.Z + (size_t)row0 * ZC + ZV + h * 256);
+    const float* Wup = F.in[I_GUP];
     float wup[16];
 #pragma unroll
     for (int j = 0; j < 16; ++j) wup[j] = Wup[j * 512 + h * 128 + d];
-    const float bg = bgate[h * 128 + d];
+    const float bg = F.in[I_GB][h * 128 + d];
+    { const int t = tid >> 3, j2 = (tid & 7) * 2; *(LAS f32x2*)(lds + GL_GLR + (t * 16 + j2) * 4) = *(const f32x2*)(F.GLR + (size_t)(row0 + t) * 16 + j2); }
+    unsigned qk[16];
+#pragma unroll
+    for (int i = 0; i < 16; ++i) { const bf16_t* zr = F.Z + (size_t)(row0 + 16 * tq + i) * ZC + h * 128 + d; qk[i] = (unsigned)zr[ZQ] | ((unsigned)zr[ZK] << 16); }
+    unsigned pv[16];
+    const int e = tid & 255, sh = __builtin_amdgcn_readfirstlane(tid >> 8);
+#pragma unroll
+    for (int i = 0; i < 16; ++i) { const bf16_t* vp = F.Z + (size_t)(row0 + 32 * sh + 2 * i) * ZC + ZV + h * 256 + e; pv[i] = (unsigned)vp[0] | ((unsigned)vp[ZC] << 16); }
+    __syncthreads();
+    float bl[16]; float run = 0.f;
+#pragma unroll
+    for (int i = 0; i < 16; ++i) { const int t = 16 * tq + i; float x = bg;
+#pragma unroll
+        for (int j4 = 0; j4 < 4; ++j4) { const f32x4 gv = *(const LAS f32x4*)(lds + GL_GLR + (t * 16 + 4 * j4) * 4);
+            x += gv[0] * wup[4 * j4] + gv[1] * wup[4 * j4 + 1] + gv[2] * wup[4 * j4 + 2] + gv[3] * wup[4 * j4 + 3]; }
+        run += log_sigmoid(x) * (1.0f / 16.0f); bl[i] = run; }
+    *(LAS float*)(lds + GL_TOT + (tq * 128 + d) * 4) = run;
+    VM_WAIT();
+    __syncthreads();
+    float offs = 0.f, blast = 0.f;
+#pragma unroll
+    for (int q = 0; q < 4; ++q) { const float v = *(const LAS float*)(lds + GL_TOT + (q * 128 + d) * 4); blast += v; if (q < tq) offs += v; }
+    { unsigned kd[8];
+#pragma unroll
+      for (int i = 0; i < 16; i += 2) { float kdv[2];
+#pragma unroll
+          for (int u2 = 0; u2 < 2; ++u2) { const int t = 16 * tq + i + u2; const float bt = offs + bl[i + u2]; const float q = bflo(qk[i + u2]), k = bfhi(qk[i + u2]);
+              const float qe = q * __expf(bt), ke = k * __expf(-bt); kdv[u2] = k * __expf(blast - bt);
+              *(LAS unsigned short*)(lds + GL_QE + t * QROW + d * 2) = (unsigned short)f2bf(qe);
+              *(LAS unsigned short*)(lds + GL_KE + t * QROW + d * 2) = (unsigned short)f2bf(ke); }
+          kd[i >> 1] = pk2(kdv[0], kdv[1]); }
+      const int sw = (d >> 1) & 7;
+      { const int o = 128 * d + 16 * ((2 * tq) ^ sw); *(u32x4*)(zk + (size_t)(o >> 8) * (ZC * 2) + (o & 255)) = (u32x4){kd[0], kd[1], kd[2], kd[3]}; }
+      { const int o = 128 * d + 16 * ((2 * tq + 1) ^ sw); *(u32x4*)(zk + (size_t)(o >> 8) * (ZC * 2) + (o & 255)) = (u32x4){kd[4], kd[5], kd[6], kd[7]}; }
+      if (tq == 0) ((float*)(F.ws + SC_DEC))[(size_t)cidx * 128 + d] = __expf(blast); }
+#pragma unroll
+    for (int c4 = 0; c4 < 4; ++c4) { const int o = 128 * e + 16 * (4 * sh + c4); *(u32x4*)(zv + (size_t)(o >> 9) * (ZC * 2) + (o & 511)) = (u32x4){pv[4 * c4], pv[4 * c4 + 1], pv[4 * c4 + 2], pv[4 * c4 + 3]}; }
+    __syncthreads();
+    if (w < 4) { const int tr = w >> 1, sc = w & 1; f32x16 sa;
+#pragma unroll
+        for (int r = 0; r < 16; ++r) sa[r] = 0.f;
+        if (sc <= tr) {
+#pragma unroll
+            for (int ks = 0; ks < 8; ++ks) { const bf16x8 a = *(const LAS bf16x8*)(lds + GL_QE + (32 * tr + l31) * QROW + (16 * ks + 8 * hh) * 2);
+                const bf16x8 bb = *(const LAS bf16x8*)(lds + GL_KE + (32 * sc + l31) * QROW + (16 * ks + 8 * hh) * 2); sa = MFMA32(a, bb, sa); } }
+#pragma unroll
+        for (int r = 0; r < 16; ++r) { const int t = 32 * tr + crow(r, hh), s_ = 32 * sc + l31; const float v = (s_ <= t) ? sa[r] : 0.f;
+            *(LAS unsigned short*)(lds + GL_P + t * SROW + s_ * 2) = (unsigned short)f2bf(v); } }
+    { const int t = tid >> 3, j = tid & 7;
+#pragma unroll
+      for (int i = 0; i < 2; ++i) { const int cc = 2 * j + i; const u32x4 v = *(const LAS u32x4*)(lds + GL_QE + t * QROW + cc * 16); *(u32x4*)(zq + (size_t)t * (ZC * 2) + 16 * (cc ^ (t & 15))) = v; } }
+    __syncthreads();
+    { const int t = tid >> 3, j = tid & 7; const u32x4 v = *(const LAS u32x4*)(lds + GL_P + t * SROW + j * 16);
+      *(u32x4*)(F.ws + SC_P + (size_t)cidx * 8192 + 128 * t + 16 * (j ^ ((t >> 1) & 7))) = v; }
+    __syncthreads();
+}
+__device__ __forceinline__ void gla_meta_unit(Frame& F, int h) {
+    LAS unsigned char* lds = F.lds; const int tid = F.tid;
+    LAS float* KD = (LAS float*)lds; LAS float* VS = (LAS float*)(lds + 8192);
+    if (tid < 128) { const int d = tid; float bsum = 0.f, bt[16], k[16];
+        for (int t = 0; t < NMETA; ++t) { float x = F.in[I_GB][h * 128 + d];
+            for (int j = 0; j < 16; ++j) x += F.GLR[(size_t)(R_META + t) * 16 + j] * F.in[I_GUP][j * 512 + h * 128 + d];
+            bsum += log_sigmoid(x) * (1.0f / 16.0f); bt[t] = bsum; k[t] = bf2f(F.Z[(size_t)(R_META + t) * ZC + ZK + h * 128 + d]); }
+        for (int t = 0; t < NMETA; ++t) KD[t * 128 + d] = k[t] * __expf(bsum - bt[t]); }
+    for (int i = tid; i < NMETA * 256; i += 512) VS[i] = bf2f(F.Z[(size_t)(R_META + (i >> 8)) * ZC + ZV + h * 256 + (i & 255)]);
+    __syncthreads();
+    float* sm = (float*)(F.ws + SC_SMETA) + (size_t)h * DK * DV;
+    for (int i = tid; i < DK * DV; i += 512) { const int d = i >> 8, e = i & 255; float a = 0.f;
+#pragma unroll
+        for (int t = 0; t < NMETA; ++t) a += KD[t * 128 + d] * VS[t * 256 + e];
+        sm[i] = a; }
+    __syncthreads();
+}
+constexpr int SQ_QE = 0, SQ_KDT = 16384, SQ_P = 32768, SQ_DEC = 40960, SQ_BUF = 41984, SQ_OT = 2 * SQ_BUF, SQ_END = SQ_OT + 64 * OROW;
+static_assert(SQ_END <= MISC_OFF, "GLA seq LDS map");
+__device__ __forceinline__ void gla_seq_unit(Frame& F, int b, int h) {
+    LAS unsigned char* lds = F.lds;
+    const int tid = F.tid, lane = F.lane, w = F.wave, l31 = lane & 31, hh = lane >> 5;
     f32x16 S[4];
-#pragma unroll
-    for (int i = 0; i < 4; ++i)
-#pragma unroll
-        for (int r = 0; r < 16; ++r) S[i][r] = 0.f;
-    for (int ci = 0; ci <= 32; ++ci) {
-        const int row0 = ci == 0 ? R_META : b * SEQ + (ci - 1) * 64, nvalid = ci == 0 ? NMETA : 64;
-        { const int t = tid >> 3, j2 = (tid & 7) * 2; f32x2 v = (f32x2){0.f, 0.f}; if (t < nvalid) v = *(const f32x2*)(F.GLR + (size_t)(row0 + t) * 16 + j2);
-          *(LAS f32x2*)(lds + GL_GLR + (t * 16 + j2) * 4) = v; }
-        unsigned qk[16];
-#pragma unroll
-        for (int i = 0; i < 16; ++i) { const int t = 16 * tq + i; const bool ok = t < nvalid; const bf16_t* zr = F.Z + (size_t)(row0 + (ok ? t : 0)) * ZC + h * 128 + d;
-            const unsigned v = (unsigned)zr[ZQ] | ((unsigned)zr[ZK] << 16); qk[i] = ok ? v : 0u; }
-        u32x4 rr[4];
-        { const int t = tid >> 3; const bool ok = (ci > 0); const u32x4* rp = (const u32x4*)(F.Z + (size_t)(row0 + (ok ? t : 0)) * ZC + ZR + h * 256 + 32 * (tid & 7));
-#pragma unroll
-          for (int i = 0; i < 4; ++i) rr[i] = rp[i]; }
-        {
-          const int e = tid & 255, sh = __builtin_amdgcn_readfirstlane(tid >> 8);
-#pragma unroll
-          for (int c4 = 0; c4 < 4; ++c4) { unsigned pw[4];
-#pragma unroll
-              for (int i2 = 0; i2 < 4; ++i2) { const int s0 = 32 * sh + 8 * c4 + 2 * i2; const bool ok0 = s0 < nvalid, ok1 = s0 + 1 < nvalid;
-                  const bf16_t* vp = F.Z + ZV + h * 256 + e;
-                  const unsigned v0 = vp[(size_t)(row0 + (ok0 ? s0 : 0)) * ZC], v1 = vp[(size_t)(row0 + (ok1 ? s0 + 1 : 0)) * ZC];
-                  pw[i2] = (ok0 ? v0 : 0u) | ((ok1 ? v1 : 0u) << 16); }
-              *(LAS u32x4*)(lds + GL_VT + e * SROW + (32 * sh + 8 * c4) * 2) = (u32x4){pw[0], pw[1], pw[2], pw[3]}; } }
+    { const float* sm = (const float*)(F.ws + SC_SMETA) + (size_t)h * DK * DV + 4 * hh * DV + 32 * w + l31;
+#pragma unroll
+      for (int dr = 0; dr < 4; ++dr)
+#pragma unroll
+          for (int r = 0; r < 16; ++r) S[dr][r] = sm[(32 * dr + (r & 3) + 8 * (r >> 2)) * DV]; }
+    const int cidx0 = (b * NH + h) * 32;
+#define SQ_STAGE(c, bi) do { const size_t r0_ = (size_t)(b * SEQ + 64 * (c)); const unsigned char* zq_ = (const unsigned char*)(F.Z + r0_ * ZC + ZQ + h * 128); const unsigned char* zk_ = (const unsigned char*)(F.Z + r0_ * ZC + ZK + h * 128); \
+        _Pragma("unroll") for (int p_ = 0; p_ < 2; ++p_) { const int o_ = p_ * 8192 + tid * 16; \
+            __builtin_amdgcn_global_load_lds((const unsigned*)(zq_ + (size_t)(o_ >> 8) * (ZC * 2) + (o_ & 255)), (LAS unsigned*)(lds + (bi) * SQ_BUF + SQ_QE + p_ * 8192 + w * 1024), 16, 0, 0); \
+            __builtin_amdgcn_global_load_lds((const unsigned*)(zk_ + (size_t)(o_ >> 8) * (ZC * 2) + (o_ & 255)), (LAS unsigned*)(lds + (bi) * SQ_BUF + SQ_KDT + p_ * 8192 + w * 1024), 16, 0, 0); } \
+        __builtin_amdgcn_global_load_lds((const unsigned*)(F.ws + SC_P + (size_t)(cidx0 + (c)) * 8192 + tid * 16), (LAS unsigned*)(lds + (bi) * SQ_BUF + SQ_P + w * 1024), 16, 0, 0); \
+        if (w == 0) __builtin_amdgcn_global_load_lds((const unsigned*)(F.ws + SC_DEC + (size_t)(cidx0 + (c)) * 512 + lane * 16), (LAS unsigned*)(lds + (bi) * SQ_BUF + SQ_DEC), 16, 0, 0); } while (0)
+#define SQ_LOADV(c, vtd) do { const size_t r0_ = (size_t)(b * SEQ + 64 * (c)); const unsigned char* zv_ = (const unsigned char*)(F.Z + r0_ * ZC + ZV + h * 256); \
+        _Pragma("unroll") for (int ks = 0; ks < 4; ++ks) { const int o_ = 128 * (32 * w + l31) + 32 * ks + 16 * hh; vtd[ks] = *(const bf16x8*)(zv_ + (size_t)(o_ >> 9) * (ZC * 2) + (o_ & 511)); } \
+        } while (0)
+#define SQ_LOADR(c, rrd) do { const u32x4* rp_ = (const u32x4*)(F.Z + ((size_t)(b * SEQ + 64 * (c)) + (tid >> 3)) * ZC + ZR + h * 256 + 32 * (tid & 7)); \
+        _Pragma("unroll") for (int i = 0; i < 4; ++i) rrd[i] = rp_[i]; } while (0)
+    bf16x8 vt[4], vtn[4]; u32x4 rr[4];
+    SQ_STAGE(0, 0); SQ_LOADV(0, vt);
+    for (int c = 0; c < 32; ++c) {
+        const int bi = c & 1; LAS unsigned char* buf = lds + bi * SQ_BUF;
+        VM_WAIT(); __syncthreads();
+        if (c + 1 < 32) { SQ_STAGE(c + 1, bi ^ 1); SQ_LOADV(c + 1, vtn); }
+        SQ_LOADR(c, rr);
+        f32x16 oa[2];
+#pragma unroll
+        for (int tr = 0; tr < 2; ++tr) {
+#pragma unroll
+            for (int r = 0; r < 16; ++r) oa[tr][r] = 0.f;
+#pragma unroll
+            for (int ks = 0; ks < 4; ++ks) { if (tr == 0 && ks >= 2) continue; const int t = 32 * tr + l31;
+                const bf16x8 a = *(const LAS bf16x8*)(buf + SQ_P + 128 * t + 16 * ((2 * ks + hh) ^ ((t >> 1) & 7))); oa[tr] = MFMA32(a, vt[ks], oa[tr]); } }
+#pragma unroll
+        for (int dr = 0; dr < 4; ++dr)
+#pragma unroll
+            for (int s2 = 0; s2 < 2; ++s2) { u32x4 bw; bw.x = pk2(S[dr][8 * s2 + 0], S[dr][8 * s2 + 1]); bw.y = pk2(S[dr][8 * s2 + 2], S[dr][8 * s2 + 3]);
+                bw.z = pk2(S[dr][8 * s2 + 4], S[dr][8 * s2 + 5]); bw.w = pk2(S[dr][8 * s2 + 6], S[dr][8 * s2 + 7]); const bf16x8 bfrag = __builtin_bit_cast(bf16x8, bw);
+#pragma unroll
+                for (int tr = 0; tr < 2; ++tr) { const int t = 32 * tr + l31, ch = 4 * dr + 2 * s2;
+                    const u32x2 a0 = *(const LAS u32x2*)(buf + SQ_QE + 256 * t + 16 * (ch ^ (t & 15)) + 8 * hh), a1 = *(const LAS u32x2*)(buf + SQ_QE + 256 * t + 16 * ((ch + 1) ^ (t & 15)) + 8 * hh);
+                    const bf16x8 a = __builtin_bit_cast(bf16x8, (u32x4){a0.x, a0.y, a1.x, a1.y}); oa[tr] = MFMA32(a, bfrag, oa[tr]); }
+                __builtin_amdgcn_sched_barrier(0); }
+#pragma unroll
+        for (int dr = 0; dr < 4; ++dr) {
+            __builtin_amdgcn_sched_barrier(0);
+#pragma unroll
+            for (int g4 = 0; g4 < 4; ++g4) { const f32x4 dc = *(const LAS f32x4*)(buf + SQ_DEC + (32 * dr + 8 * g4 + 4 * hh) * 4);
+#pragma unroll
+                for (int q = 0; q < 4; ++q) S[dr][4 * g4 + q] *= dc[q]; }
+#pragma unroll
+            for (int ks = 0; ks < 4; ++ks) { const int d = 32 * dr + l31; const bf16x8 a = *(const LAS bf16x8*)(buf + SQ_KDT + 128 * d + 16 * ((2 * ks + hh) ^ ((d >> 1) & 7))); S[dr] = MFMA32(a, vt[ks], S[dr]); } }
+#pragma unroll
+        for (int tr = 0; tr < 2; ++tr)
+#pragma unroll
+            for (int r = 0; r < 16; ++r) *(LAS unsigned short*)(lds + SQ_OT + (32 * tr + crow(r, hh)) * OROW + (32 * w + l31) * 2) = (unsigned short)f2bf(oa[tr][r]);
         __syncthreads();
-        float bl[16]; float run = 0.f;
-#pragma unroll
-        for (int i = 0; i < 16; ++i) { const int t = 16 * tq + i; float x = bg;
-#pragma unroll
-            for (int j4 = 0; j4 < 4; ++j4) { const f32x4 gv = *(const LAS f32x4*)(lds + GL_GLR + (t * 16 + 4 * j4) * 4);
-                x += gv[0] * wup[4 * j4] + gv[1] * wup[4 * j4 + 1] + gv[2] * wup[4 * j4 + 2] + gv[3] * wup[4 * j4 + 3]; }
-            const float gval = t < nvalid ? log_sigmoid(x) * (1.0f / 16.0f) : 0.f; run += gval; bl[i] = run; }
-        *(LAS float*)(lds + GL_TOT + (tq * 128 + d) * 4) = run;
-        __syncthreads();
-        float offs = 0.f, blast = 0.f;
-#pragma unroll
-        for (int q = 0; q < 4; ++q) { const float v = *(const LAS float*)(lds + GL_TOT + (q * 128 + d) * 4); blast += v; if (q < tq) offs += v; }
-        { unsigned kd[8];
-#pragma unroll
-          for (int i = 0; i < 16; i += 2) { float kdv[2];
-#pragma unroll
-              for (int u2 = 0; u2 < 2; ++u2) { const int t = 16 * tq + i + u2; const float bt = offs + bl[i + u2]; const float q = bflo(qk[i + u2]), k = bfhi(qk[i + u2]);
-                  const float qe = q * __expf(bt), ke = k * __expf(-bt); kdv[u2] = k * __expf(blast - bt);
-                  *(LAS unsigned short*)(lds + GL_QE + t * QROW + d * 2) = (unsigned short)f2bf(qe);
-                  *(LAS unsigned short*)(lds + GL_KE + t * QROW + d * 2) = (unsigned short)f2bf(ke); }
-              kd[i >> 1] = pk2(kdv[0], kdv[1]); }
-          *(LAS u32x4*)(lds + GL_KDT + d * SROW + (16 * tq) * 2) = (u32x4){kd[0], kd[1], kd[2], kd[3]};
-          *(LAS u32x4*)(lds + GL_KDT + d * SROW + (16 * tq + 8) * 2) = (u32x4){kd[4], kd[5], kd[6], kd[7]};
-          if (tq == 0) *(LAS float*)(lds + GL_DEC + d * 4) = __expf(blast); }
-        __syncthreads();
-        if (w < 4) { const int tr = w >> 1, sc = w & 1; f32x16 sa;
-#pragma unroll
-            for (int r = 0; r < 16; ++r) sa[r] = 0.f;
-            if (sc <= tr) {
-#pragma unroll
-                for (int ks = 0; ks < 8; ++ks) { const bf16x8 a = *(const LAS bf16x8*)(lds + GL_QE + (32 * tr + l31) * QROW + (16 * ks + 8 * hh) * 2);
-                    const bf16x8 bb = *(const LAS bf16x8*)(lds + GL_KE + (32 * sc + l31) * QROW + (16 * ks + 8 * hh) * 2); sa = MFMA32(a, bb, sa); } }
-#pragma unroll
-            for (int r = 0; r < 16; ++r) { const int t = 32 * tr + crow(r, hh), s = 32 * sc + l31; const float v = (s <= t) ? sa[r] : 0.f;
-                *(LAS unsigned short*)(lds + GL_P + t * SROW + s * 2) = (unsigned short)f2bf(v); } }
-        __syncthreads();
-        { bf16x8 vt[4];
-#pragma unroll
-          for (int ks = 0; ks < 4; ++ks) vt[ks] = *(const LAS bf16x8*)(lds + GL_VT + (32 * w + l31) * SROW + (16 * ks + 8 * hh) * 2);
-          f32x16 oa[2];
-#pragma unroll
-          for (int tr = 0; tr < 2; ++tr) {
-#pragma unroll
-              for (int r = 0; r < 16; ++r) oa[tr][r] = 0.f;
-#pragma unroll
-              for (int ks = 0; ks < 4; ++ks) { if (tr == 0 && ks >= 2) continue;
-                  const bf16x8 a = *(const LAS bf16x8*)(lds + GL_P + (32 * tr + l31) * SROW + (16 * ks + 8 * hh) * 2); oa[tr] = MFMA32(a, vt[ks], oa[tr]); } }
-#pragma unroll
-          for (int dr = 0; dr < 4; ++dr)
-#pragma unroll
-              for (int s2 = 0; s2 < 2; ++s2) { u32x4 bw; bw.x = pk2(S[dr][8 * s2 + 0], S[dr][8 * s2 + 1]); bw.y = pk2(S[dr][8 * s2 + 2], S[dr][8 * s2 + 3]);
-                  bw.z = pk2(S[dr][8 * s2 + 4], S[dr][8 * s2 + 5]); bw.w = pk2(S[dr][8 * s2 + 6], S[dr][8 * s2 + 7]); const bf16x8 bfrag = __builtin_bit_cast(bf16x8, bw);
-#pragma unroll
-                  for (int tr = 0; tr < 2; ++tr) { const int dcol = 32 * dr + 16 * s2 + 4 * hh;
-                      const u32x2 a0 = *(const LAS u32x2*)(lds + GL_QE + (32 * tr + l31) * QROW + dcol * 2), a1 = *(const LAS u32x2*)(lds + GL_QE + (32 * tr + l31) * QROW + (dcol + 8) * 2);
-                      const bf16x8 a = __builtin_bit_cast(bf16x8, (u32x4){a0.x, a0.y, a1.x, a1.y}); oa[tr] = MFMA32(a, bfrag, oa[tr]); } }
-#pragma unroll
-          for (int dr = 0; dr < 4; ++dr) {
-#pragma unroll
-              for (int g4 = 0; g4 < 4; ++g4) { const f32x4 dc = *(const LAS f32x4*)(lds + GL_DEC + (32 * dr + 8 * g4 + 4 * hh) * 4);
-#pragma unroll
-                  for (int q = 0; q < 4; ++q) S[dr][4 * g4 + q] *= dc[q]; }
-#pragma unroll
-              for (int ks = 0; ks < 4; ++ks) { const bf16x8 a = *(const LAS bf16x8*)(lds + GL_KDT + (32 * dr + l31) * SROW + (16 * ks + 8 * hh) * 2); S[dr] = MFMA32(a, vt[ks], S[dr]); } }
-          if (ci > 0) {
-#pragma unroll
-              for (int tr = 0; tr < 2; ++tr)
-#pragma unroll
-                  for (int r = 0; r < 16; ++r) *(LAS unsigned short*)(lds + GL_OT + (32 * tr + crow(r, hh)) * OROW + (32 * w + l31) * 2) = (unsigned short)f2bf(oa[tr][r]); } }
-        __syncthreads();
-        if (ci > 0) { const int t = tid >> 3, j8 = tid & 7; float ov[32]; float ss = 0.f;
-#pragma unroll
-            for (int i = 0; i < 4; ++i) { const u32x4 ow = *(const LAS u32x4*)(lds + GL_OT + t * OROW + (32 * j8 + 8 * i) * 2); const unsigned* op = (const unsigned*)&ow;
-#pragma unroll
-                for (int q = 0; q < 4; ++q) { const float a = bflo(op[q]), c = bfhi(op[q]); ov[8 * i + 2 * q] = a; ov[8 * i + 2 * q + 1] = c; ss += a * a + c * c; } }
-            ss += __shfl_xor(ss, 1); ss += __shfl_xor(ss, 2); ss += __shfl_xor(ss, 4);
-            const float rs = __builtin_amdgcn_rsqf(ss * (1.0f / 256.0f) + EPS);
-            u32x4* op = (u32x4*)(F.Z + (size_t)(row0 + t) * ZC + ZR + h * 256 + 32 * j8);
-#pragma unroll
-            for (int i = 0; i < 4; ++i) { const unsigned* rp = (const unsigned*)&rr[i]; u32x4 ww; unsigned* wp = (unsigned*)&ww;
-#pragma unroll
-                for (int q = 0; q < 4; ++q) wp[q] = pk2(ov[8 * i + 2 * q] * rs * bflo(rp[q]), ov[8 * i + 2 * q + 1] * rs * bfhi(rp[q]));
-                op[i] = ww; } }
-    }
-    float* gs = F.out + O_GLAP + ((size_t)(b * NH + h) * DK) * DV;
-#pragma unroll
-    for (int dr = 0; dr < 4; ++dr)
-#pragma unroll
-        for (int r = 0; r < 16; ++r) gs[(size_t)(32 * dr + crow(r, hh)) * DV + 32 * w + l31] = S[dr][r];
+        { const int t = tid >> 3, j8 = tid & 7; float ss = 0.f;
+#pragma unroll
+          for (int i = 0; i < 4; ++i) { const u32x4 ow = *(const LAS u32x4*)(lds + SQ_OT + t * OROW + (32 * j8 + 8 * i) * 2); const unsigned* op = (const unsigned*)&ow;
+#pragma unroll
+              for (int q = 0; q < 4; ++q) { const float a = bflo(op[q]), cc = bfhi(op[q]); ss += a * a + cc * cc; } }
+          ss += __shfl_xor(ss, 1); ss += __shfl_xor(ss, 2); ss += __shfl_xor(ss, 4);
+          const float rs = __builtin_amdgcn_rsqf(ss * (1.0f / 256.0f) + EPS);
+          u32x4* op = (u32x4*)(F.Z + (size_t)(b * SEQ + 64 * c + t) * ZC + ZR + h * 256 + 32 * j8);
+#pragma unroll
+          for (int i = 0; i < 4; ++i) { const u32x4 ow = *(const LAS u32x4*)(lds + SQ_OT + t * OROW + (32 * j8 + 8 * i) * 2); const unsigned* ovp = (const unsigned*)&ow;
+              const unsigned* rp = (const unsigned*)&rr[i]; u32x4 ww; unsigned* wp = (unsigned*)&ww;
+#pragma unroll
+              for (int q = 0; q < 4; ++q) wp[q] = pk2(bflo(ovp[q]) * rs * bflo(rp[q]), bfhi(ovp[q]) * rs * bfhi(rp[q]));
+              op[i] = ww; } }
+#pragma unroll
+        for (int i = 0; i < 4; ++i) vt[i] = vtn[i];
+    }
+#undef SQ_STAGE
+#undef SQ_LOADV
+#undef SQ_LOADR
+    { int hh2 = hh, col2 = 32 * w + l31; asm volatile("" : "+v"(hh2), "+v"(col2));
+      float* gs = F.out + O_GLAP + ((size_t)(b * NH + h) * DK) * DV + 4 * hh2 * DV + col2;
+#pragma unroll
+      for (int dr = 0; dr < 4; ++dr)
+#pragma unroll
+          for (int r = 0; r < 16; ++r) gs[(32 * dr + (r & 3) + 8 * (r >> 2)) * DV] = S[dr][r]; }
     __syncthreads();
 }
 
@@ -727,15 +776,15 @@
     }
 }
 
-__device__ __forceinline__ void p4_mixers(Frame& F) {
+__device__ __forceinline__ void p4a_prep(Frame& F) {
+    for (int u = F.bid; u < 1028; u += F.G) { if (u < 1024) gla_prep_unit(F, u >> 7, (u >> 5) & 3, u & 31); else gla_meta_unit(F, u - 1024); }
+}
+__device__ __forceinline__ void p4_mixers(Frame& F, int kinds) {
     const int bid = F.bid, G = F.G;
-#ifndef P4M
-#define P4M 15
-#endif
-    if (bid < 32) { if (P4M & 1) gla_prompt_unit(F, bid >> 2, bid & 3); }
-    else if (bid < 160) { if (P4M & 2) s5_prompt_unit(F, (bid - 32) >> 4, (bid - 32) & 15); }
+    if (bid < 32) { if (kinds & 1) gla_seq_unit(F, bid >> 2, bid & 3); }
+    else if (bid < 160) { if (kinds & 2) s5_prompt_unit(F, (bid - 32) >> 4, (bid - 32) & 15); }
     else { const int nb = G - 160;
-        for (int u = bid - 160; u < 640; u += nb) { if (u < 512) { if (P4M & 4) gla_sample_unit(F, u >> 2, u & 3); } else { if (P4M & 8) s5_sample_unit(F, u - 512); } } }
+        for (int u = bid - 160; u < 640; u += nb) { if (u < 512) { if (kinds & 4) gla_sample_unit(F, u >> 2, u & 3); } else { if (kinds & 8) s5_sample_unit(F, u - 512); } } }
 }
 
 constexpr int N_PHASES = 11;
@@ -758,33 +807,40 @@
 #endif
 #define IN(k) (((PHM >> (k)) & 1) && lo <= (k) && (k) < hi)
 #define SEAM(k) do { if (IN(k) && IN((k) + 1)) xcd_barrier(bar); } while (0)
+#ifndef REPM
+#define REPM 0
+#endif
+#define REPS(k) _Pragma("unroll") for (int rep_ = 0; rep_ <= ((REPM >> (k)) & 1); ++rep_, (void)(rep_ <= ((REPM >> (k)) & 1) ? (xcd_barrier(bar), 0) : 0))
     const bf16_t* WT1 = (const bf16_t*)(args.ws + WS_WT1); const bf16_t* WD1 = (const bf16_t*)(args.ws + WS_WD1); const bf16_t* WIN = (const bf16_t*)(args.ws + WS_WIN); const bf16_t* WGO = (const bf16_t*)(args.ws + WS_WGO);
     const bf16_t* WGLU = (const bf16_t*)(args.ws + WS_WGLU); const bf16_t* WO = (const bf16_t*)(args.ws + WS_WO); const bf16_t* WT2 = (const bf16_t*)(args.ws + WS_WT2); const bf16_t* WD2 = (const bf16_t*)(args.ws + WS_WD2);
 
-    if (IN(0)) { p0_prologue(F); } SEAM(0);
-    if (IN(1)) {
+    if (IN(0)) REPS(0) { p0_prologue(F); } SEAM(0);
+    if (IN(1)) REPS(1) {
         pg8::Gemm g{F.XB, WT1, R_PAD, 5632, D, D}; pg8::StaticOrder S; S.init(R_PAD, 5632, F.G, F.bid);
         pg8::EpiGU E{F.HID, FF, F.SSQ}; pg8::gemm_phase(F.lds, g, S, E); } SEAM(1);
-    if (IN(2)) {
+    if (IN(2)) REPS(2) {
         pg8::Gemm g{F.HID, WD1, R_PAD, D, FF, FF}; pg8::StaticOrder S; S.init(R_PAD, D, F.G, F.bid);
         pg8::EpiRes E{0, F.in[I_XP], F.in[I_XS], F.in[I_META], F.H, F.XB, F.SSQ, 0.5f}; pg8::gemm_phase(F.lds, g, S, E); } SEAM(2);
-    if (IN(3)) {
+    if (IN(3)) REPS(3) {
         pg8::Gemm g{F.XB, WIN, R_PAD, NWIN, D, D}; pg8::StaticOrder S; S.init(R_PAD, NWIN, F.G, F.bid);
         pg8::EpiZ E{F.Z, F.GT, F.GLR, F.SSQ}; pg8::gemm_phase(F.lds, g, S, E); } SEAM(3);
-    if (IN(4)) { p4_mixers(F); } SEAM(4);
-    if (IN(5)) {
+#ifndef P4SPLIT
+#define P4SPLIT 0
+#endif
+    if (IN(4)) { p4a_prep(F); xcd_barrier(bar); if (P4SPLIT) { p4_mixers(F, P4SPLIT); xcd_barrier(bar); p4_mixers(F, 15 ^ P4SPLIT); } else p4_mixers(F, 15); } SEAM(4);
+    if (IN(5)) REPS(5) {
         pg8::Gemm g{F.Z + ZU, WGLU, R_TOK, 2048, D, ZC}; pg8::StaticOrder S; S.init(R_TOK, 2048, F.G, F.bid);
         pg8::EpiGLU E{F.GT, F.Z}; pg8::gemm_phase(F.lds, g, S, E); } SEAM(5);
-    if (IN(6)) {
+    if (IN(6)) REPS(6) {
         pg8::Gemm g{F.Z + ZR, WGO, R_TOK, D, D, ZC}; pg8::StaticOrder S; S.init(R_TOK, D, F.G, F.bid);
         pg8::EpiGO E{F.GT, F.Z, F.Z + 1024}; pg8::gemm_phase(F.lds, g, S, E); } SEAM(6);
-    if (IN(7)) {
+    if (IN(7)) REPS(7) {
         pg8::Gemm g{F.Z + 1024, WO, R_TOK, D, D, ZC}; pg8::StaticOrder S; S.init(R_TOK, D, F.G, F.bid);
         pg8::EpiRes E{1, nullptr, nullptr, nullptr, F.H, F.XB2, F.SSQ, 1.0f}; pg8::gemm_phase(F.lds, g, S, E); } SEAM(7);
-    if (IN(8)) {
+    if (IN(8)) REPS(8) {
         pg8::Gemm g{F.XB2, WT2, R_TOK, 5632, D, D}; pg8::StaticOrder S; S.init(R_TOK, 5632, F.G, F.bid);
         pg8::EpiGU E{F.HID, FF, F.SSQ}; pg8::gemm_phase(F.lds, g, S, E); } SEAM(8);
-    if (IN(9)) {
+    if (IN(9)) REPS(9) {
         pg8::Gemm g{F.HID, WD2, R_TOK, D, FF, FF}; pg8::StaticOrder S; S.init(R_TOK, D, F.G, F.bid);
         pg8::EpiRes E{1, nullptr, nullptr, nullptr, F.H, nullptr, F.SSQ, 0.5f}; pg8::gemm_phase(F.lds, g, S, E); } SEAM(9);
     if (IN(10)) { p10_final(F); }
```

Measured after the change: 1.691 ms. 15.3% less time.
